# Kernel optimization log

Measured on AMD Instinct MI355X. Metric: run time of the kernel, lower is better.

The kernel has to match this reference:

```python
"""Two-layer interleaved hybrid decoder trunk (causal).

Layer i uses token mixer (i mod 2) alone, followed by a dense SwiGLU channel mixer
and a gated per-layer input embedding:
  mixer 0: Mamba-2 SSD (grouped B/C, depthwise causal conv on x/B/C, chunked scan,
           SiLU-gated group RMSNorm)
  mixer 1: dilated sliding-window attention, three head groups with (window, dilation)
           = (128,1), (512,4), (2048,16), keys gathered by stride, QK-norm, ALiBi,
           per-head outputs of the three groups merged by their softmax denominators.
Inputs:  x (BATCH, SEQ, D_MODEL) f32, p (DEPTH, BATCH, SEQ, 256) f32, plus weights.
Output:  (BATCH, SEQ, D_MODEL).
"""
import math
import jax, jax.numpy as jnp
from jax import lax

D_MODEL = 1024
BATCH = 4
SEQ = 4096
DEPTH = 2

N_MIXERS = 2
N_MAMBA_LAYERS = (DEPTH + 1) // 2
N_ATTN_LAYERS = DEPTH // 2

SSM_EXPAND = 2
D_INNER = SSM_EXPAND * D_MODEL
SSM_HEAD_DIM = 64
SSM_HEADS = D_INNER // SSM_HEAD_DIM
SSM_GROUPS = 4
SSM_HEADS_PER_GROUP = SSM_HEADS // SSM_GROUPS
SSM_STATE = 128
CONV_WIDTH = 4
SSD_CHUNK = 128
CONV_DIM = D_INNER + 2 * SSM_GROUPS * SSM_STATE
IN_PROJ_DIM = 2 * D_INNER + 2 * SSM_GROUPS * SSM_STATE + SSM_HEADS

ATT_HEAD_DIM = 64
ATT_HEADS = D_MODEL // ATT_HEAD_DIM
DIL_PATTERNS = ((128, 1), (512, 4), (2048, 16))
N_DIL_GROUPS = len(DIL_PATTERNS)
QKV_DIM = N_DIL_GROUPS * 3 * ATT_HEADS * ATT_HEAD_DIM

FFN_HIDDEN = ((-(-8 * D_MODEL // 3) + 255) // 256) * 256

PLE_DIM = 256

NORM_EPS = 1e-6


def rmsnorm(x, gain):
    xf = x.astype(jnp.float32)
    y = xf * lax.rsqrt(jnp.mean(xf * xf, axis=-1, keepdims=True) + NORM_EPS)
    return (y * gain.astype(jnp.float32)).astype(x.dtype)


def causal_depthwise_conv(u, w, bias):
    k_width, chans = w.shape
    out = lax.conv_general_dilated(
        u, w[:, None, :].astype(u.dtype), window_strides=(1,),
        padding=[(k_width - 1, 0)], dimension_numbers=("NWC", "WIO", "NWC"),
        feature_group_count=chans)
    return out + bias.astype(u.dtype)


def ssd_chunked(x, dt, a, bm, cm):
    """Mamba-2 state-space duality, chunked form.
    x: (B, T, H, P), dt: (B, T, H), a: (H,) negative, bm/cm: (B, T, G, N)."""
    f32 = jnp.float32
    b, t = x.shape[:2]
    nc, cl = t // SSD_CHUNK, SSD_CHUNK
    g, hg = SSM_GROUPS, SSM_HEADS_PER_GROUP
    xs = (x.astype(f32) * dt[..., None]).reshape(b, nc, cl, g, hg, SSM_HEAD_DIM)
    a_dt = (dt * a).reshape(b, nc, cl, g, hg).transpose(0, 1, 3, 4, 2)
    a_cs = jnp.cumsum(a_dt, axis=-1)
    bc = bm.astype(f32).reshape(b, nc, cl, g, SSM_STATE)
    cc = cm.astype(f32).reshape(b, nc, cl, g, SSM_STATE)
    causal = jnp.tril(jnp.ones((cl, cl), dtype=bool))
    seg = a_cs[..., :, None] - a_cs[..., None, :]
    lmat = jnp.exp(jnp.where(causal, seg, -jnp.inf))
    cb = jnp.einsum("bclgn,bcsgn->bcgls", cc, bc)
    y_diag = jnp.einsum("bcgls,bcghls,bcsghp->bclghp", cb, lmat, xs)
    decay = jnp.exp(a_cs[..., -1:] - a_cs)
    states = jnp.einsum("bclgn,bcghl,bclghp->bcghpn", bc, decay, xs)
    chunk_decay = jnp.exp(a_cs[..., -1])

    def step(carry, inp):
        st, dec = inp
        return carry * dec[..., None, None] + st, carry

    init = jnp.zeros((b, g, hg, SSM_HEAD_DIM, SSM_STATE), f32)
    _, prev = lax.scan(step, init, (jnp.moveaxis(states, 1, 0), jnp.moveaxis(chunk_decay, 1, 0)))
    prev = jnp.moveaxis(prev, 0, 1)
    y_off = jnp.einsum("bclgn,bcghpn,bcghl->bclghp", cc, prev, jnp.exp(a_cs))
    return (y_diag + y_off).reshape(b, t, SSM_HEADS, SSM_HEAD_DIM)


def mamba2_mixer(h, w_in, conv_w, conv_b, dt_bias, a_log, d_skip, norm_w, w_out):
    b, t, _ = h.shape
    zxbcdt = h @ w_in.astype(h.dtype)
    z = zxbcdt[..., :D_INNER]
    xbc = zxbcdt[..., D_INNER:D_INNER + CONV_DIM]
    dt_raw = zxbcdt[..., D_INNER + CONV_DIM:]
    xbc = jax.nn.silu(causal_depthwise_conv(xbc, conv_w, conv_b))
    xs = xbc[..., :D_INNER]
    bm = xbc[..., D_INNER:D_INNER + SSM_GROUPS * SSM_STATE].reshape(b, t, SSM_GROUPS, SSM_STATE)
    cm = xbc[..., D_INNER + SSM_GROUPS * SSM_STATE:].reshape(b, t, SSM_GROUPS, SSM_STATE)
    dt = jax.nn.softplus(dt_raw.astype(jnp.float32) + dt_bias.astype(jnp.float32))
    a = -jnp.exp(a_log.astype(jnp.float32))
    xh = xs.reshape(b, t, SSM_HEADS, SSM_HEAD_DIM)
    y = ssd_chunked(xh, dt, a, bm, cm)
    y = y + xh.astype(jnp.float32) * d_skip.astype(jnp.float32)[:, None]
    y = y.reshape(b, t, D_INNER) * jax.nn.silu(z.astype(jnp.float32))
    y = rmsnorm(y.reshape(b, t, SSM_GROUPS, -1), norm_w.reshape(SSM_GROUPS, -1)).reshape(b, t, D_INNER)
    return y.astype(h.dtype) @ w_out.astype(h.dtype)


def alibi_slopes(n_heads):
    return 2.0 ** (-8.0 * jnp.arange(1, n_heads + 1, dtype=jnp.float32) / n_heads)


def dilated_group_attention(q, k, v, window, dilation, slopes):
    """Causal attention to positions t, t-d, t-2d, ..., t-window.
    q/k/v: (B, T, H, E). Keys are gathered by stride (residue classes mod d);
    within a residue class the pattern is a band of width window/d, evaluated in
    blocks of window/d queries against the current and previous key block.
    Returns output (B, T, H, E) and log softmax denominator (B, T, H)."""
    f32 = jnp.float32
    b, t, nh, e = q.shape
    span = window // dilation
    blk = span
    lu = t // dilation
    nb = -(-lu // blk)
    lp = nb * blk

    def to_blocks(arr):
        arr = arr.reshape(b, lu, dilation, nh, e)
        arr = jnp.pad(arr, ((0, 0), (0, lp - lu), (0, 0), (0, 0), (0, 0)))
        return arr.reshape(b, nb, blk, dilation, nh, e)

    qb, kb, vb = to_blocks(q.astype(f32)), to_blocks(k.astype(f32)), to_blocks(v.astype(f32))
    pad_prev = ((0, 0), (1, 0), (0, 0), (0, 0), (0, 0), (0, 0))
    kcat = jnp.concatenate([jnp.pad(kb, pad_prev)[:, :nb], kb], axis=2)
    vcat = jnp.concatenate([jnp.pad(vb, pad_prev)[:, :nb], vb], axis=2)
    scores = jnp.einsum("bnqrhe,bnkrhe->bnrhqk", qb, kcat) * (1.0 / math.sqrt(e))
    qi = jnp.arange(blk)[:, None]
    ki = jnp.arange(2 * blk)[None, :]
    dist = qi + blk - ki
    in_band = (dist >= 0) & (dist <= span)
    key_u = jnp.arange(nb)[:, None] * blk - blk + jnp.arange(2 * blk)[None, :]
    valid = in_band[None] & (key_u >= 0)[:, None, :]
    bias = -slopes[:, None, None] * (dilation * dist).astype(f32)[None]
    logits = jnp.where(valid[None, :, None, None], scores + bias[None, None, None], -jnp.inf)
    lse = jax.nn.logsumexp(logits, axis=-1)
    probs = jnp.exp(logits - lse[..., None])
    out = jnp.einsum("bnrhqk,bnkrhe->bnqrhe", probs, vcat)
    out = out.reshape(b, lp, dilation, nh, e)[:, :lu].reshape(b, t, nh, e)
    lse = lse.transpose(0, 1, 4, 2, 3).reshape(b, lp, dilation, nh)[:, :lu].reshape(b, t, nh)
    return out, lse


def dilated_attention_mixer(h, w_qkv, q_gain, k_gain, w_o):
    b, t, _ = h.shape
    qkv = (h @ w_qkv.astype(h.dtype)).reshape(b, t, N_DIL_GROUPS, 3, ATT_HEADS, ATT_HEAD_DIM)
    q = rmsnorm(qkv[:, :, :, 0], q_gain)
    k = rmsnorm(qkv[:, :, :, 1], k_gain)
    v = qkv[:, :, :, 2]
    slopes = alibi_slopes(ATT_HEADS)
    outs, lses = [], []
    for g, (window, dilation) in enumerate(DIL_PATTERNS):
        o_g, l_g = dilated_group_attention(q[:, :, g], k[:, :, g], v[:, :, g], window, dilation, slopes)
        outs.append(o_g)
        lses.append(l_g)
    alpha = jax.nn.softmax(jnp.stack(lses), axis=0)
    o = jnp.einsum("gbth,gbthe->bthe", alpha, jnp.stack(outs))
    return o.reshape(b, t, ATT_HEADS * ATT_HEAD_DIM).astype(h.dtype) @ w_o.astype(h.dtype)


def swiglu(h, w_gate, w_up, w_down):
    return (jax.nn.silu(h @ w_gate.astype(h.dtype)) * (h @ w_up.astype(h.dtype))) @ w_down.astype(h.dtype)


def setup_inputs(seed: int = 0) -> dict:
    key = jax.random.key(seed)
    ks = jax.random.split(key, 24)
    f32 = jnp.float32

    def nrm(k, shape, scale):
        return jax.random.normal(k, shape, f32) * scale

    nm, na = N_MAMBA_LAYERS, N_ATTN_LAYERS
    dt0 = jnp.exp(jax.random.uniform(ks[8], (nm, SSM_HEADS), f32, math.log(1e-3), math.log(1e-1)))
    return {
        "x": nrm(ks[0], (BATCH, SEQ, D_MODEL), 1.0),
        "p": nrm(ks[1], (DEPTH, BATCH, SEQ, PLE_DIM), 1.0),
        "norm_mix": 1.0 + nrm(ks[2], (DEPTH, D_MODEL), 0.02),
        "norm_ffn": 1.0 + nrm(ks[3], (DEPTH, D_MODEL), 0.02),
        "ssm_w_in": nrm(ks[4], (nm, D_MODEL, IN_PROJ_DIM), D_MODEL ** -0.5),
        "ssm_conv_w": nrm(ks[5], (nm, CONV_WIDTH, CONV_DIM), CONV_WIDTH ** -0.5),
        "ssm_conv_b": nrm(ks[6], (nm, CONV_DIM), 0.02),
        "ssm_dt_bias": dt0 + jnp.log(-jnp.expm1(-dt0)),
        "ssm_a_log": jnp.log(jax.random.uniform(ks[9], (nm, SSM_HEADS), f32, 1.0, 16.0)),
        "ssm_d_skip": 1.0 + nrm(ks[10], (nm, SSM_HEADS), 0.1),
        "ssm_norm_w": 1.0 + nrm(ks[11], (nm, D_INNER), 0.02),
        "ssm_w_out": nrm(ks[12], (nm, D_INNER, D_MODEL), D_INNER ** -0.5),
        "att_w_qkv": nrm(ks[13], (na, D_MODEL, QKV_DIM), D_MODEL ** -0.5),
        "att_q_norm": 1.0 + nrm(ks[14], (na, ATT_HEAD_DIM), 0.02),
        "att_k_norm": 1.0 + nrm(ks[15], (na, ATT_HEAD_DIM), 0.02),
        "att_w_o": nrm(ks[16], (na, ATT_HEADS * ATT_HEAD_DIM, D_MODEL), (ATT_HEADS * ATT_HEAD_DIM) ** -0.5),
        "ffn_w_gate": nrm(ks[17], (DEPTH, D_MODEL, FFN_HIDDEN), D_MODEL ** -0.5),
        "ffn_w_up": nrm(ks[18], (DEPTH, D_MODEL, FFN_HIDDEN), D_MODEL ** -0.5),
        "ffn_w_down": nrm(ks[19], (DEPTH, FFN_HIDDEN, D_MODEL), FFN_HIDDEN ** -0.5),
        "ple_w_proj": nrm(ks[20], (DEPTH, PLE_DIM, D_MODEL), PLE_DIM ** -0.5),
        "ple_w_gate": nrm(ks[21], (DEPTH, D_MODEL, D_MODEL), D_MODEL ** -0.5),
    }


def reference(x, p, norm_mix, norm_ffn, ssm_w_in, ssm_conv_w, ssm_conv_b, ssm_dt_bias,
              ssm_a_log, ssm_d_skip, ssm_norm_w, ssm_w_out, att_w_qkv, att_q_norm,
              att_k_norm, att_w_o, ffn_w_gate, ffn_w_up, ffn_w_down, ple_w_proj, ple_w_gate):
    for i in range(DEPTH):
        j = i // N_MIXERS
        h = rmsnorm(x, norm_mix[i])
        if i % N_MIXERS == 0:
            mix = mamba2_mixer(h, ssm_w_in[j], ssm_conv_w[j], ssm_conv_b[j], ssm_dt_bias[j],
                               ssm_a_log[j], ssm_d_skip[j], ssm_norm_w[j], ssm_w_out[j])
        else:
            mix = dilated_attention_mixer(h, att_w_qkv[j], att_q_norm[j], att_k_norm[j], att_w_o[j])
        x = x + mix.astype(x.dtype)
        x = x + swiglu(rmsnorm(x, norm_ffn[i]), ffn_w_gate[i], ffn_w_up[i], ffn_w_down[i]).astype(x.dtype)
        gate = jax.nn.sigmoid((x @ ple_w_gate[i].astype(x.dtype)).astype(jnp.float32))
        ple = (p[i].astype(x.dtype) @ ple_w_proj[i].astype(x.dtype)).astype(jnp.float32)
        x = x + (gate * ple).astype(x.dtype)
    return x
```

## Files before the change

### kernel.hip

```cpp
#include <hip/hip_runtime.h>
#include <cstdio>
#include <cstdint>

#ifndef DUP_PHASE
#define DUP_PHASE 0
#define DUP_N 0
#endif

#define LAS __attribute__((address_space(3)))
#define GAS __attribute__((address_space(1)))
typedef unsigned short bf16_t;
typedef short bf16x8 __attribute__((ext_vector_type(8)));
typedef float f32x4 __attribute__((ext_vector_type(4)));
typedef float f32x2 __attribute__((ext_vector_type(2)));
typedef unsigned u32x4 __attribute__((ext_vector_type(4)));
typedef unsigned u32x2 __attribute__((ext_vector_type(2)));
typedef __bf16 bf16x2_t __attribute__((ext_vector_type(2)));
typedef float f32x16_ __attribute__((ext_vector_type(16)));
typedef float f32x16 __attribute__((ext_vector_type(16)));
typedef short s16x4 __attribute__((ext_vector_type(4)));
typedef short v4i16_t __attribute__((ext_vector_type(4)));

constexpr int M_ = 16384, D_ = 1024, T_ = 4096, NB_ = 4;
constexpr int DIN = 2048, XBC = 3072, INP = 5152;
constexpr int FF = 2816, PLED = 256;
constexpr int QG = 3072, QKVD = 9216;
constexpr float EPS = 1e-6f;
constexpr float LOG2E = 1.4426950408889634f;
constexpr float QSCALE = 0.125f * LOG2E;
constexpr int NWAVES = 8, NTHREADS = 512;

constexpr size_t MiB = 1u << 20;
constexpr size_t WS_CTL = 0, CTL_ZERO_BYTES = 64 * 1024;
constexpr size_t WS_SS = 1 * MiB;
constexpr size_t WS_DT = 2 * MiB;
constexpr size_t WS_GN = 4 * MiB;
constexpr size_t WS_LSE = 6 * MiB;
constexpr size_t WS_WDT = 7 * MiB;
constexpr size_t WS_W = 8 * MiB;
constexpr size_t W_XBC = WS_W;
constexpr size_t W_Z = W_XBC + (size_t)3072 * 1024 * 2;
constexpr size_t W_OUT = W_Z + (size_t)2048 * 1024 * 2;
constexpr size_t W_GU0 = W_OUT + (size_t)1024 * 2048 * 2;
constexpr size_t W_D0 = W_GU0 + (size_t)5632 * 1024 * 2;
constexpr size_t W_PG0 = W_D0 + (size_t)1024 * 2816 * 2;
constexpr size_t W_PP0 = W_PG0 + (size_t)1024 * 1024 * 2;
constexpr size_t W_GU1 = W_PP0 + (size_t)1024 * 256 * 2;
constexpr size_t W_D1 = W_GU1 + (size_t)5632 * 1024 * 2;
constexpr size_t W_QKV = W_D1 + (size_t)1024 * 2816 * 2;
constexpr size_t W_O = W_QKV + (size_t)9216 * 1024 * 2;
constexpr size_t W_PG1 = W_O + (size_t)1024 * 1024 * 2;
constexpr size_t W_PP1 = W_PG1 + (size_t)1024 * 1024 * 2;
constexpr size_t W_END = W_PP1 + (size_t)1024 * 256 * 2;
static_assert(W_GU1 >= 40 * MiB, "layer-0 weights must cover the V buffer");
static_assert(W_END == 80 * MiB, "weight map");
constexpr size_t WS_XB = 80 * MiB;
constexpr size_t WS_BIG = 112 * MiB;
constexpr size_t WS_AUX = 208 * MiB;
constexpr size_t WS_PB = 240 * MiB;
constexpr size_t WS_END = 256 * MiB;

struct QKVSet { bf16_t* q; bf16_t* k; bf16_t* v; };
__device__ __forceinline__ QKVSet qkv_set(unsigned char* ws, float* out, int which) {
    QKVSet r;
    if (which == 0) { bf16_t* B = (bf16_t*)(ws + WS_BIG); r.q = B; r.k = B + (size_t)16 * MiB; r.v = B + (size_t)32 * MiB; }
    else { r.q = (bf16_t*)(ws + WS_XB); r.k = (bf16_t*)out + (size_t)16 * MiB; r.v = (bf16_t*)(ws + WS_W); }
    return r;
}

__device__ __forceinline__ unsigned cvtpk(float lo, float hi) { f32x2 v = {lo, hi}; bf16x2_t b = __builtin_convertvector(v, bf16x2_t); return __builtin_bit_cast(unsigned, b); }
__device__ __forceinline__ float bflo(unsigned w) { return __uint_as_float(w << 16); }
__device__ __forceinline__ float bfhi(unsigned w) { return __uint_as_float(w & 0xffff0000u); }
__device__ __forceinline__ float fast_exp2(float x) { return __builtin_amdgcn_exp2f(x); }
__device__ __forceinline__ float fast_rcp(float x) { return __builtin_amdgcn_rcpf(x); }
__device__ __forceinline__ float sigmoidf_(float x) { return fast_rcp(1.f + fast_exp2(-x * LOG2E)); }
__device__ __forceinline__ float siluf_(float x) { return x * sigmoidf_(x); }
__device__ __forceinline__ float wave_sum(float v) {
#pragma unroll
    for (int o = 1; o < 64; o <<= 1) v += __shfl_xor(v, o);
    return v;
}
__device__ __forceinline__ float rstd_ss(const float* SS, int row) {
    const f32x4* p = (const f32x4*)(SS + (size_t)row * 16);
    const f32x4 a = p[0], b = p[1], c = p[2], d = p[3];
    const float s = ((a.x + a.y) + (a.z + a.w)) + ((b.x + b.y) + (b.z + b.w)) + ((c.x + c.y) + (c.z + c.w)) + ((d.x + d.y) + (d.z + d.w));
    return rsqrtf(s * (1.f / 1024.f) + EPS);
}
#define LDS_WAIT() asm volatile("s_waitcnt lgkmcnt(0)" ::: "memory")
__device__ __forceinline__ unsigned off_b(unsigned row, unsigned ch) { return 256u * row + 16u * (ch ^ (((row & 3) << 2) | ((row >> 2) & 3))); }

namespace pg8 {
constexpr int BM = 256, BK = 64, HALF = 128, HTB = HALF * BK * 2, STAGE_BYTES = 8 * HTB, NXCD = 8, WGM = 8;
__host__ __device__ __forceinline__ int lds_byte(int r, int c) { const int st = (r >> 4) * 2 + (c >> 5), rr = r & 15, cc = c & 31, ob = rr * 64 + cc * 2; return st * 1024 + (ob ^ (((ob >> 9) & 1) << 5)); }
__host__ __device__ __forceinline__ void stage_rc(int b, int& R, int& C) { const int st = b / 1024, sb = b % 1024, swz = sb ^ (((sb >> 9) & 1) << 5); R = (st >> 1) * 16 + swz / 64; C = (st & 1) * 32 + (swz % 64) / 2; }
__host__ __device__ __forceinline__ int perm32(int rho) { const int n = rho >> 4, i = rho & 15; return 8 * (i >> 2) + 4 * n + (i & 3); }

struct Unit { int pm, pn; };
struct Gemm { const bf16_t* A; const bf16_t* Bt; int M, N, K, lda; };

struct StaticOrder {
    int nM, nN, nwg, G, c;
    __host__ __device__ void init(int M, int N, int G_, int c_) { nM = M / BM; nN = N / BM; nwg = nM * nN; G = G_; c = c_; }
    __host__ __device__ bool next(int i, Unit& u) const {
        const long L = (long)i * G + c; if (L >= nwg) return false;
        int wgid = (int)L; { const int q = nwg / NXCD, r = nwg % NXCD, xcd = wgid % NXCD, off = wgid / NXCD; wgid = (xcd < r ? xcd * (q + 1) : r * (q + 1) + (xcd - r) * q) + off; }
        const int nig = WGM * nN, gid = wgid / nig, fm = gid * WGM, gsz = (nM - fm) < WGM ? (nM - fm) : WGM;
        u.pm = fm + ((wgid % nig) % gsz); u.pn = (wgid % nig) / gsz; return true;
    }
};

template <class Epi, class Sched, bool ALIGN_EPI = true, bool SP2 = true>
__device__ __forceinline__ void gemm_phase(LAS unsigned char* lds, const int tid, const Gemm g, const Sched& S, const Epi& E) {
    const int wid = __builtin_amdgcn_readfirstlane(tid >> 6), lane = tid & 63, wr = wid >> 2, wc = wid & 3, fr = lane & 15, fq = lane >> 4;
    const int K = g.K, nt = K / BK, lda = g.lda;
    unsigned voffA[2], voffB[2];
#pragma unroll
    for (int i = 0; i < 2; ++i) { int R, C; stage_rc(tid * 16 + i * 8192, R, C); const int Rb = Epi::PERM ? ((R & ~31) + perm32(R & 31)) : R;
        voffA[i] = (unsigned)(R * lda + C) * 2u; voffB[i] = (unsigned)(Rb * K + C) * 2u; }
    const size_t kstep = (size_t)(BK * 2);
    const size_t hstepA = (size_t)HALF * lda * 2, hstepB = (size_t)HALF * K * 2;
    const size_t tstepA = 2 * hstepA, tstepB = 2 * hstepB;
    const unsigned ldsw = (unsigned)wid * 1024u;
    const int aoff = lds_byte(wr * 64 + fr, fq * 8), boff = lds_byte(wc * 32 + fr, fq * 8);
#define PG8_SA(b, h) (((b) * 2 + (h)) * HTB)
#define PG8_SB(b, h) ((4 + (b) * 2 + (h)) * HTB)
#define PG8_STAGE(bufoff, gbase, voff) do { _Pragma("unroll") for (int _i = 0; _i < 2; ++_i) \
        __builtin_amdgcn_global_load_lds((const unsigned*)((const char*)(gbase) + (voff)[_i]), (LAS unsigned*)(lds + (bufoff) + ldsw + _i * 8192), 16, 0, 0); } while (0)
#define PG8_LDA(dst, b, h) do { _Pragma("unroll") for (int m = 0; m < 4; ++m) _Pragma("unroll") for (int k = 0; k < 2; ++k) dst[m][k] = *(const LAS bf16x8*)(lds + PG8_SA(b, h) + aoff + m * 2048 + k * 1024); } while (0)
#define PG8_LDB(dst, b, h) do { _Pragma("unroll") for (int n = 0; n < 2; ++n) _Pragma("unroll") for (int k = 0; k < 2; ++k) dst[n][k] = *(const LAS bf16x8*)(lds + PG8_SB(b, h) + boff + n * 2048 + k * 1024); } while (0)
#define PG8_MMA(ai, bj, At, Bt) do { __builtin_amdgcn_s_setprio(1); _Pragma("unroll") for (int m = 0; m < 4; ++m) _Pragma("unroll") for (int n = 0; n < 2; ++n) _Pragma("unroll") for (int k = 0; k < 2; ++k) \
        acc[ai][bj][m][n] = __builtin_amdgcn_mfma_f32_16x16x32_bf16(Bt[n][k], At[m][k], acc[ai][bj][m][n], 0, 0, 0); __builtin_amdgcn_s_setprio(0); } while (0)
#define PG8_WAIT_V(n) asm volatile("s_waitcnt vmcnt(" #n ")" ::: "memory")
#define PG8_WAIT_L(n) asm volatile("s_waitcnt lgkmcnt(" #n ")" ::: "memory")
#define PG8_BAR __builtin_amdgcn_s_barrier()
#define PG8_SCHED __builtin_amdgcn_sched_barrier(0)
    Unit cur, nxt; int ui = 0;
    if (!S.next(0, cur)) return;
    f32x4 acc[2][2][4][2];
#pragma unroll
    for (int a = 0; a < 2; ++a)
#pragma unroll
        for (int b = 0; b < 2; ++b)
#pragma unroll
            for (int m = 0; m < 4; ++m)
#pragma unroll
                for (int n = 0; n < 2; ++n) acc[a][b][m][n] = (f32x4){0.f, 0.f, 0.f, 0.f};
    bf16x8 At[4][2], B0[2][2], B1[2][2];
    const char* cA = (const char*)g.A + (size_t)cur.pm * tstepA; const char* cB = (const char*)g.Bt + (size_t)cur.pn * tstepB;
    if constexpr (Epi::SEG) E.unit_begin(cur, ui, tid);
    if constexpr (SP2) {
        PG8_STAGE(PG8_SB(0, 0), cB, voffB); PG8_STAGE(PG8_SB(0, 1), cB + hstepB, voffB); PG8_STAGE(PG8_SA(0, 0), cA, voffA); PG8_STAGE(PG8_SA(0, 1), cA + hstepA, voffA);
        if (wr == 1) PG8_BAR;
        PG8_WAIT_V(2); PG8_BAR;
        PG8_STAGE(PG8_SB(1, 0), cB + kstep, voffB); PG8_STAGE(PG8_SA(1, 0), cA + kstep, voffA); PG8_STAGE(PG8_SB(1, 1), cB + hstepB + kstep, voffB);
        PG8_WAIT_V(6); PG8_BAR;
    } else {
        PG8_STAGE(PG8_SB(0, 0), cB, voffB); PG8_STAGE(PG8_SA(0, 0), cA, voffA); PG8_STAGE(PG8_SB(0, 1), cB + hstepB, voffB); PG8_STAGE(PG8_SA(0, 1), cA + hstepA, voffA);
        if (wr == 1) PG8_BAR;
        PG8_WAIT_V(4); PG8_BAR;
        PG8_STAGE(PG8_SB(1, 0), cB + kstep, voffB); PG8_STAGE(PG8_SA(1, 0), cA + kstep, voffA); PG8_STAGE(PG8_SB(1, 1), cB + hstepB + kstep, voffB);
        PG8_WAIT_V(6); PG8_BAR;
    }
    for (;;) {
        const bool has_next = S.next(ui + 1, nxt);
        const char* nA = has_next ? (const char*)g.A + (size_t)nxt.pm * tstepA : cA; const char* nB = has_next ? (const char*)g.Bt + (size_t)nxt.pn * tstepB : cB;
#pragma clang loop unroll(disable)
        for (int t = 0; t < nt; t += 2) {
            if constexpr (Epi::SEG) { if (t && (t & 7) == 0) { PG8_SCHED; E.seg_scale(acc, (t >> 3) - 1, ui, wr, fr); PG8_SCHED; } }
            const bool last = (t == nt - 2);
            const char* a1 = cA + (size_t)(t + 1) * kstep;
            const char* a2 = last ? nA : cA + (size_t)(t + 2) * kstep; const char* b2 = last ? nB : cB + (size_t)(t + 2) * kstep;
            const char* a3 = a2 + kstep; const char* b3 = b2 + kstep;
            if constexpr (SP2) {
            PG8_LDB(B0, 0, 0); PG8_LDB(B1, 0, 1); PG8_SCHED; PG8_LDA(At, 0, 0); PG8_STAGE(PG8_SA(1, 1), a1 + hstepA, voffA);
            PG8_WAIT_V(8); PG8_WAIT_L(0); PG8_BAR; PG8_MMA(0, 0, At, B0); PG8_MMA(0, 1, At, B1); PG8_BAR; PG8_SCHED;
            PG8_LDA(At, 0, 1); PG8_STAGE(PG8_SB(0, 0), b2, voffB); PG8_STAGE(PG8_SB(0, 1), b2 + hstepB, voffB); PG8_STAGE(PG8_SA(0, 0), a2, voffA);
            PG8_WAIT_V(8); PG8_WAIT_L(0); PG8_BAR; PG8_MMA(1, 0, At, B0); PG8_MMA(1, 1, At, B1); PG8_BAR; PG8_SCHED;
            PG8_LDB(B0, 1, 0); PG8_LDB(B1, 1, 1); PG8_SCHED; PG8_LDA(At, 1, 0); PG8_STAGE(PG8_SA(0, 1), a2 + hstepA, voffA);
            PG8_WAIT_V(8); PG8_WAIT_L(0); PG8_BAR; PG8_MMA(0, 0, At, B0); PG8_MMA(0, 1, At, B1); PG8_BAR; PG8_SCHED;
            PG8_LDA(At, 1, 1); PG8_STAGE(PG8_SB(1, 0), b3, voffB); PG8_STAGE(PG8_SB(1, 1), b3 + hstepB, voffB); PG8_STAGE(PG8_SA(1, 0), a3, voffA);
            PG8_WAIT_V(8); PG8_WAIT_L(0); PG8_BAR; PG8_MMA(1, 0, At, B0); PG8_MMA(1, 1, At, B1); PG8_BAR; PG8_SCHED;
            } else {
            PG8_LDB(B0, 0, 0); PG8_SCHED; PG8_LDA(At, 0, 0); PG8_STAGE(PG8_SA(1, 1), a1 + hstepA, voffA);
            PG8_WAIT_L(8); PG8_BAR; PG8_WAIT_L(0); PG8_MMA(0, 0, At, B0); PG8_BAR; PG8_SCHED;
            PG8_LDB(B1, 0, 1); PG8_STAGE(PG8_SB(0, 0), b2, voffB);
            PG8_BAR; PG8_WAIT_L(0); PG8_MMA(0, 1, At, B1); PG8_BAR;
            PG8_LDA(At, 0, 1); PG8_STAGE(PG8_SA(0, 0), a2, voffA);
            PG8_BAR; PG8_WAIT_L(0); PG8_MMA(1, 0, At, B0); PG8_BAR; PG8_SCHED;
            PG8_STAGE(PG8_SB(0, 1), b2 + hstepB, voffB);
            PG8_WAIT_V(6); PG8_BAR; PG8_MMA(1, 1, At, B1); PG8_BAR;
            PG8_LDB(B0, 1, 0); PG8_SCHED; PG8_LDA(At, 1, 0); PG8_STAGE(PG8_SA(0, 1), a2 + hstepA, voffA);
            PG8_WAIT_L(8); PG8_BAR; PG8_WAIT_L(0); PG8_MMA(0, 0, At, B0); PG8_BAR; PG8_SCHED;
            PG8_LDB(B1, 1, 1); PG8_STAGE(PG8_SB(1, 0), b3, voffB);
            PG8_BAR; PG8_WAIT_L(0); PG8_MMA(0, 1, At, B1); PG8_BAR;
            PG8_LDA(At, 1, 1); PG8_STAGE(PG8_SA(1, 0), a3, voffA);
            PG8_BAR; PG8_WAIT_L(0); PG8_MMA(1, 0, At, B0); PG8_BAR; PG8_SCHED;
            PG8_STAGE(PG8_SB(1, 1), b3 + hstepB, voffB);
            PG8_WAIT_V(6); PG8_BAR; PG8_MMA(1, 1, At, B1); PG8_BAR;
            }
        }
        if constexpr (ALIGN_EPI) { if (wr == 0) PG8_BAR; }
        if constexpr (Epi::SEG) { PG8_SCHED; E.seg_scale(acc, 3, ui, wr, fr); PG8_SCHED; }
        E(acc, cur, wr, wc, fr, fq);
        if (!has_next) break;
#pragma unroll
        for (int a = 0; a < 2; ++a)
#pragma unroll
            for (int b = 0; b < 2; ++b)
#pragma unroll
                for (int m = 0; m < 4; ++m)
#pragma unroll
                    for (int n = 0; n < 2; ++n) acc[a][b][m][n] = (f32x4){0.f, 0.f, 0.f, 0.f};
        cur = nxt; cA = nA; cB = nB; ++ui;
        if constexpr (Epi::SEG) E.unit_begin(cur, ui, tid);
        if constexpr (ALIGN_EPI) { if (wr == 1) PG8_BAR; }
    }
    PG8_WAIT_V(0);
    if constexpr (!ALIGN_EPI) { if (wr == 0) PG8_BAR; }
    PG8_BAR;
#undef PG8_SA
#undef PG8_SB
#undef PG8_STAGE
#undef PG8_LDA
#undef PG8_LDB
#undef PG8_MMA
#undef PG8_WAIT_V
#undef PG8_WAIT_L
#undef PG8_BAR
#undef PG8_SCHED
}

typedef f32x4 Acc[2][2][4][2];
__device__ __forceinline__ void rs_fill(const float* SS, int pm, LAS float* tab, int wr, int wc, int fr, int fq) {
    const int tid = (wr * 4 + wc) * 64 + fq * 16 + fr;
    if (tid < 256) tab[tid] = rstd_ss(SS, pm * BM + tid);
    asm volatile("s_waitcnt lgkmcnt(0)" ::: "memory");
    __builtin_amdgcn_s_barrier();
    asm volatile("" ::: "memory");
}

struct EpiStore {
    static constexpr bool PERM = true, SEG = false;
    bf16_t* O; int ldc; const float* SS; LAS float* tab;
    __device__ __forceinline__ void operator()(const Acc& acc, const Unit& u, int wr, int wc, int fr, int fq) const {
        if (SS) rs_fill(SS, u.pm, tab, wr, wc, fr, fq);
#pragma unroll
        for (int ai = 0; ai < 2; ++ai)
#pragma unroll
            for (int m = 0; m < 4; ++m) {
                const int row = u.pm * BM + ai * HALF + wr * 64 + m * 16 + fr;
                const float rs = SS ? tab[ai * HALF + wr * 64 + m * 16 + fr] : 1.f;
                bf16_t* rowp = O + (size_t)row * ldc + u.pn * BM + wc * 32 + 8 * fq;
#pragma unroll
                for (int bj = 0; bj < 2; ++bj) {
                    const f32x4 v0 = acc[ai][bj][m][0] * rs, v1 = acc[ai][bj][m][1] * rs;
                    u32x4 w; w.x = cvtpk(v0[0], v0[1]); w.y = cvtpk(v0[2], v0[3]); w.z = cvtpk(v1[0], v1[1]); w.w = cvtpk(v1[2], v1[3]);
                    *(u32x4*)(rowp + bj * HALF) = w;
                }
                asm volatile("" ::: "memory");
            }
    }
};
struct EpiZ {
    static constexpr bool PERM = true, SEG = false;
    bf16_t* Y; const float* SS; float* GN; LAS float* tab;
    __device__ __forceinline__ void operator()(const Acc& acc, const Unit& u, int wr, int wc, int fr, int fq) const {
        rs_fill(SS, u.pm, tab, wr, wc, fr, fq);
#pragma unroll
        for (int ai = 0; ai < 2; ++ai)
#pragma unroll
            for (int m = 0; m < 4; ++m) {
                const int row = u.pm * BM + ai * HALF + wr * 64 + m * 16 + fr;
                const float rs = tab[ai * HALF + wr * 64 + m * 16 + fr];
                bf16_t* rowp = Y + (size_t)row * XBC + u.pn * BM + wc * 32 + 8 * fq;
                float ssum = 0.f;
#pragma unroll
                for (int bj = 0; bj < 2; ++bj) {
                    const u32x4 yv = *(const u32x4*)(rowp + bj * HALF);
                    const f32x4 z0 = acc[ai][bj][m][0] * rs, z1 = acc[ai][bj][m][1] * rs;
                    float o[8];
                    o[0] = bflo(yv.x) * siluf_(z0[0]); o[1] = bfhi(yv.x) * siluf_(z0[1]); o[2] = bflo(yv.y) * siluf_(z0[2]); o[3] = bfhi(yv.y) * siluf_(z0[3]);
                    o[4] = bflo(yv.z) * siluf_(z1[0]); o[5] = bfhi(yv.z) * siluf_(z1[1]); o[6] = bflo(yv.w) * siluf_(z1[2]); o[7] = bfhi(yv.w) * siluf_(z1[3]);
#pragma unroll
                    for (int j = 0; j < 8; ++j) ssum += o[j] * o[j];
                    u32x4 w; w.x = cvtpk(o[0], o[1]); w.y = cvtpk(o[2], o[3]); w.z = cvtpk(o[4], o[5]); w.w = cvtpk(o[6], o[7]);
                    *(u32x4*)(rowp + bj * HALF) = w;
                }
                ssum += __shfl_xor(ssum, 16); ssum += __shfl_xor(ssum, 32);
                if (fq == 0) GN[(size_t)row * 32 + u.pn * 4 + wc] = ssum;
                asm volatile("" ::: "memory");
            }
    }
};
template <bool GATE, bool FINAL, bool SEG_ = false> struct EpiRes {
    static constexpr bool PERM = true, SEG = SEG_;
    float* xout; const bf16_t* xin; bf16_t* xb; float* SS; const bf16_t* ple;
    const float* GN; LAS float* seg;
    __device__ __forceinline__ void unit_begin(const Unit& u, int ui, int tid) const {
        if (tid < 256) {
            const f32x4* gp = (const f32x4*)(GN + (size_t)(u.pm * BM + tid) * 32);
            float sg[4];
#pragma unroll
            for (int g = 0; g < 4; ++g) { const f32x4 a = gp[2 * g], b = gp[2 * g + 1]; asm volatile("" ::: "memory"); sg[g] = rsqrtf((((a[0] + a[1]) + (a[2] + a[3])) + ((b[0] + b[1]) + (b[2] + b[3]))) * (1.f / 512.f) + EPS); }
            f32x4 o; o[0] = sg[0] / sg[1]; o[1] = sg[1] / sg[2]; o[2] = sg[2] / sg[3]; o[3] = sg[3];
            *(LAS f32x4*)(seg + ((ui & 1) * 256 + tid) * 4) = o;
        }
    }
    __device__ __forceinline__ void seg_scale(Acc& acc, int sgi, int ui, int wr, int fr) const {
#pragma unroll
        for (int ai = 0; ai < 2; ++ai)
#pragma unroll
            for (int m = 0; m < 4; ++m) { const float f = seg[((ui & 1) * 256 + ai * HALF + wr * 64 + m * 16 + fr) * 4 + sgi];
#pragma unroll
                for (int bj = 0; bj < 2; ++bj)
#pragma unroll
                    for (int n = 0; n < 2; ++n) acc[ai][bj][m][n] *= f; }
    }
    __device__ __forceinline__ void operator()(const Acc& acc, const Unit& u, int wr, int wc, int fr, int fq) const {
#pragma unroll
        for (int ai = 0; ai < 2; ++ai)
#pragma unroll
            for (int m = 0; m < 4; ++m) {
                const int row = u.pm * BM + ai * HALF + wr * 64 + m * 16 + fr;
                const size_t rb = (size_t)row * D_ + u.pn * BM + wc * 32 + 8 * fq;
                float ssum = 0.f;
#pragma unroll
                for (int bj = 0; bj < 2; ++bj) {
                    const size_t off = rb + bj * HALF;
                    const u32x4 xo = *(const u32x4*)(xin + off);
                    f32x4 a0 = acc[ai][bj][m][0], a1 = acc[ai][bj][m][1];
                    if (GATE) { const u32x4 pv = *(const u32x4*)(ple + off);
                        a0[0] = sigmoidf_(a0[0]) * bflo(pv.x); a0[1] = sigmoidf_(a0[1]) * bfhi(pv.x); a0[2] = sigmoidf_(a0[2]) * bflo(pv.y); a0[3] = sigmoidf_(a0[3]) * bfhi(pv.y);
                        a1[0] = sigmoidf_(a1[0]) * bflo(pv.z); a1[1] = sigmoidf_(a1[1]) * bfhi(pv.z); a1[2] = sigmoidf_(a1[2]) * bflo(pv.w); a1[3] = sigmoidf_(a1[3]) * bfhi(pv.w); }
                    f32x4 x0, x1;
                    x0[0] = bflo(xo.x) + a0[0]; x0[1] = bfhi(xo.x) + a0[1]; x0[2] = bflo(xo.y) + a0[2]; x0[3] = bfhi(xo.y) + a0[3];
                    x1[0] = bflo(xo.z) + a1[0]; x1[1] = bfhi(xo.z) + a1[1]; x1[2] = bflo(xo.w) + a1[2]; x1[3] = bfhi(xo.w) + a1[3];
                    ssum += ((x0[0] * x0[0] + x0[1] * x0[1]) + (x0[2] * x0[2] + x0[3] * x0[3])) + ((x1[0] * x1[0] + x1[1] * x1[1]) + (x1[2] * x1[2] + x1[3] * x1[3]));
                    if (FINAL) { *(f32x4*)(xout + off) = x0; *(f32x4*)(xout + off + 4) = x1; }
                    else { u32x4 w; w.x = cvtpk(x0[0], x0[1]); w.y = cvtpk(x0[2], x0[3]); w.z = cvtpk(x1[0], x1[1]); w.w = cvtpk(x1[2], x1[3]); *(u32x4*)(xb + off) = w; }
                }
                ssum += __shfl_xor(ssum, 16); ssum += __shfl_xor(ssum, 32);
                if (SS && fq == 0) SS[(size_t)row * 16 + u.pn * 4 + wc] = ssum;
                if (m & 1) asm volatile("" ::: "memory");
            }
    }
};
struct EpiGU {
    static constexpr bool PERM = true, SEG = false;
    bf16_t* H; const float* SS; LAS float* tab;
    __device__ __forceinline__ void operator()(const Acc& acc, const Unit& u, int wr, int wc, int fr, int fq) const {
        rs_fill(SS, u.pm, tab, wr, wc, fr, fq);
#pragma unroll
        for (int ai = 0; ai < 2; ++ai)
#pragma unroll
            for (int m = 0; m < 4; ++m) {
                const int row = u.pm * BM + ai * HALF + wr * 64 + m * 16 + fr;
                const float rs = tab[ai * HALF + wr * 64 + m * 16 + fr];
                float o[8];
#pragma unroll
                for (int n = 0; n < 2; ++n) {
                    const f32x4 gq = acc[ai][0][m][n] * rs, uq = acc[ai][1][m][n] * rs;
#pragma unroll
                    for (int j = 0; j < 4; ++j) o[4 * n + j] = siluf_(gq[j]) * uq[j];
                }
                u32x4 w; w.x = cvtpk(o[0], o[1]); w.y = cvtpk(o[2], o[3]); w.z = cvtpk(o[4], o[5]); w.w = cvtpk(o[6], o[7]);
                *(u32x4*)(H + (size_t)row * FF + u.pn * HALF + wc * 32 + 8 * fq) = w;
                asm volatile("" ::: "memory");
            }
    }
};
struct EpiQKV {
    static constexpr bool PERM = true, SEG = false;
    bf16_t* Oq; long dk, dv; const float* SS; const float* qg; const float* kg; LAS float* tab;
    __device__ __forceinline__ void operator()(const Acc& acc, const Unit& u, int wr, int wc, int fr, int fq) const {
        const int tid = (wr * 4 + wc) * 64 + fq * 16 + fr;
        f32x4 s0, s1, s2, s3;
        if (tid < 256) { const f32x4* p = (const f32x4*)(SS + (size_t)(u.pm * BM + tid) * 16); s0 = p[0]; s1 = p[1]; s2 = p[2]; s3 = p[3]; }
        const int type = u.pn >> 2;
        bf16_t* O = Oq + ((type == 1) ? dk : (type == 2) ? dv : 0l);
        f32x4 gn[2][2];
        const float* gp = (type == 0) ? qg : kg;
#pragma unroll
        for (int bj = 0; bj < 2; ++bj)
#pragma unroll
            for (int n = 0; n < 2; ++n) gn[bj][n] = (type < 2) ? *(const f32x4*)(gp + 32 * bj + 8 * fq + 4 * n) : (f32x4){1.f, 1.f, 1.f, 1.f};
        float f[8];
        if (type < 2) {
#pragma unroll
            for (int i = 0; i < 8; ++i) { const int ai = i >> 2, m = i & 3; f32x4 q = acc[ai][0][m][0] * acc[ai][0][m][0];
                q += acc[ai][0][m][1] * acc[ai][0][m][1]; q += acc[ai][1][m][0] * acc[ai][1][m][0]; q += acc[ai][1][m][1] * acc[ai][1][m][1];
                f[i] = (q[0] + q[1]) + (q[2] + q[3]); }
#pragma unroll
            for (int i = 0; i < 8; ++i) f[i] += __shfl_xor(f[i], 16);
#pragma unroll
            for (int i = 0; i < 8; ++i) f[i] += __shfl_xor(f[i], 32);
        }
        if (tid < 256) { const float s = ((s0.x + s0.y) + (s0.z + s0.w)) + ((s1.x + s1.y) + (s1.z + s1.w)) + ((s2.x + s2.y) + (s2.z + s2.w)) + ((s3.x + s3.y) + (s3.z + s3.w));
            tab[tid] = rsqrtf(s * (1.f / 1024.f) + EPS); }
        asm volatile("s_waitcnt lgkmcnt(0)" ::: "memory");
        __builtin_amdgcn_s_barrier();
        asm volatile("" ::: "memory");
#pragma unroll
        for (int i = 0; i < 8; ++i) { const float rs = tab[(i >> 2) * HALF + wr * 64 + (i & 3) * 16 + fr];
            if (type < 2) { float rr = rs * rsqrtf(rs * rs * f[i] * (1.f / 64.f) + EPS); if (type == 0) rr *= QSCALE; f[i] = rr; } else f[i] = rs; }
#pragma unroll
        for (int ai = 0; ai < 2; ++ai)
#pragma unroll
            for (int m = 0; m < 4; ++m) {
                const int row = u.pm * BM + ai * HALF + wr * 64 + m * 16 + fr;
                const float rr = f[ai * 4 + m];
                bf16_t* rowp = O + (size_t)row * D_ + (u.pn & 3) * BM + wc * 64 + 8 * fq;
#pragma unroll
                for (int bj = 0; bj < 2; ++bj) {
                    const f32x4 v0 = acc[ai][bj][m][0] * gn[bj][0] * rr, v1 = acc[ai][bj][m][1] * gn[bj][1] * rr;
                    u32x4 w; w.x = cvtpk(v0[0], v0[1]); w.y = cvtpk(v0[2], v0[3]); w.z = cvtpk(v1[0], v1[1]); w.w = cvtpk(v1[2], v1[3]);
                    *(u32x4*)(rowp + bj * 32) = w;
                }
                if (m & 1) asm volatile("" ::: "memory");
            }
    }
};
}

#define XB_TMO      128
#define XB_XCNT(j)  (256  + 64 * (j))
#define XB_XSUB(j)  (1280 + 64 * (j))
#define XB_XGEN(j)  (2304 + 64 * (j))
#define XB_TOP      3328
#define XB_TOPGEN   3392
#define XCD_BAR_WORDS 3456
#define XB_SPIN_CAP (1u << 20)
__device__ __forceinline__ unsigned xb_ld(unsigned* p)              { return __hip_atomic_load(p, __ATOMIC_RELAXED, __HIP_MEMORY_SCOPE_AGENT); }
__device__ __forceinline__ unsigned xb_add(unsigned* p, unsigned v) { return __hip_atomic_fetch_add(p, v, __ATOMIC_RELAXED, __HIP_MEMORY_SCOPE_AGENT); }
__device__ __forceinline__ unsigned xb_xcc_id() { return (unsigned)__builtin_amdgcn_s_getreg((3 << 11) | 20) & 0xFu; }
#define XB_SPIN(cond, bar) do { unsigned _sp = 0; while (cond) { __builtin_amdgcn_s_sleep(1); \
    if ((++_sp & 255u) == 0u) { if (xb_ld(&(bar)[XB_TMO])) break; if (_sp > XB_SPIN_CAP) { atomicAdd(&(bar)[XB_TMO], 1u); break; } } } } while (0)
struct XcdBarrier { unsigned* bar; unsigned x; volatile LAS unsigned* st; };
__device__ __forceinline__ XcdBarrier xcd_barrier_post(unsigned* bar, volatile LAS unsigned* st) {
    XcdBarrier b; b.bar = bar; b.x = xb_xcc_id(); b.st = st;
    if (threadIdx.x == 0) (void)xb_add(&bar[XB_XCNT(b.x)], 1u);
    return b;
}
__device__ __forceinline__ void xcd_barrier_complete(unsigned* bar, unsigned x, unsigned& nloc, unsigned& nx) {
    const unsigned G = gridDim.x * gridDim.y * gridDim.z;
    unsigned sum, cnt, mine, sp = 0u;
    for (;;) {
        sum = 0u; cnt = 0u; mine = 0u;
#pragma unroll
        for (unsigned j = 0; j < 16; ++j) { const unsigned c = xb_ld(&bar[XB_XCNT(j)]); sum += c; cnt += (c > 0u) ? 1u : 0u; mine = (j == x) ? c : mine; }
        if (sum == G) break;
        __builtin_amdgcn_s_sleep(1);
        if ((++sp & 255u) == 0u) { if (xb_ld(&bar[XB_TMO])) break; if (sp > XB_SPIN_CAP) { atomicAdd(&bar[XB_TMO], 1u); break; } }
    }
    nloc = mine > 0u ? mine : 1u; nx = cnt > 0u ? cnt : 1u;
}
__device__ __forceinline__ void xcd_barrier(const XcdBarrier& b, unsigned& epoch) {
    asm volatile("s_waitcnt vmcnt(0)" ::: "memory");
    __syncthreads();
    if (threadIdx.x == 0) {
        unsigned* bar = b.bar;
        __builtin_amdgcn_s_waitcnt(0);
        unsigned nloc = b.st[0], nx = b.st[1];
        if (nloc == 0u) { xcd_barrier_complete(bar, b.x, nloc, nx); b.st[0] = nloc; b.st[1] = nx; }
        const unsigned old = xb_add(&bar[XB_XSUB(b.x)], 1u);
        if ((old + 1u) % nloc == 0u) {
            __builtin_amdgcn_fence(__ATOMIC_RELEASE, "agent");
            asm volatile("s_waitcnt vmcnt(0)" ::: "memory");
            const unsigned og = xb_add(&bar[XB_TOP], 1u);
            if ((og + 1u) % nx == 0u) xb_add(&bar[XB_TOPGEN], 1u);
        }
        XB_SPIN(xb_ld(&bar[XB_TOPGEN]) <= epoch, bar);
        __builtin_amdgcn_fence(__ATOMIC_ACQUIRE, "agent");
        asm volatile("s_waitcnt vmcnt(0)" ::: "memory");
    }
    ++epoch;
    __syncthreads();
}

constexpr int RING_BYTES = 131072;
constexpr int LDS_BYTES = 163840;
constexpr int LDSCTL_OFF = LDS_BYTES - 128, MISC_OFF = LDSCTL_OFF;

struct Args { const float* in[21]; float* out; unsigned char* ws; int ph_lo, ph_hi; };
enum { I_X = 0, I_P, I_NMIX, I_NFFN, I_WIN, I_CW, I_CB, I_DTB, I_ALOG, I_DSKIP, I_SNW, I_WOUT, I_WQKV, I_QN, I_KN, I_WO, I_FG, I_FU, I_FD, I_PP, I_PG };

struct Frame {
    LAS unsigned char* lds;
    int tid, lane, wave;
    const Args& a;
    __device__ __forceinline__ Frame(const Args& a_) : a(a_) {}
};

struct WDesc { const float* src; const float* src2; const float* gain; bf16_t* dst; int ld, K, nslots, mode, colbase; };
constexpr int NWMAT = 13;
__device__ __forceinline__ WDesc wdesc(const Frame& F, int mi) {
    WDesc w; w.src2 = nullptr; w.gain = nullptr; w.mode = 0; w.colbase = 0;
    unsigned char* ws = F.a.ws;
    switch (mi) {
    case 0: w.src = F.a.in[I_WIN]; w.ld = INP; w.K = 1024; w.nslots = 3072; w.colbase = 2048; w.gain = F.a.in[I_NMIX]; w.dst = (bf16_t*)(ws + W_XBC); break;
    case 1: w.src = F.a.in[I_WIN]; w.ld = INP; w.K = 1024; w.nslots = 2048; w.colbase = 0; w.gain = F.a.in[I_NMIX]; w.dst = (bf16_t*)(ws + W_Z); break;
    case 2: w.src = F.a.in[I_WOUT]; w.ld = 1024; w.K = 2048; w.nslots = 1024; w.gain = F.a.in[I_SNW]; w.dst = (bf16_t*)(ws + W_OUT); break;
    case 3: w.src = F.a.in[I_FG]; w.src2 = F.a.in[I_FU]; w.ld = FF; w.K = 1024; w.nslots = 5632; w.mode = 1; w.gain = F.a.in[I_NFFN]; w.dst = (bf16_t*)(ws + W_GU0); break;
    case 4: w.src = F.a.in[I_FG] + (size_t)1024 * FF; w.src2 = F.a.in[I_FU] + (size_t)1024 * FF; w.ld = FF; w.K = 1024; w.nslots = 5632; w.mode = 1; w.gain = F.a.in[I_NFFN] + 1024; w.dst = (bf16_t*)(ws + W_GU1); break;
    case 5: w.src = F.a.in[I_FD]; w.ld = 1024; w.K = FF; w.nslots = 1024; w.dst = (bf16_t*)(ws + W_D0); break;
    case 6: w.src = F.a.in[I_FD] + (size_t)FF * 1024; w.ld = 1024; w.K = FF; w.nslots = 1024; w.dst = (bf16_t*)(ws + W_D1); break;
    case 7: w.src = F.a.in[I_WQKV]; w.ld = QKVD; w.K = 1024; w.nslots = QKVD; w.mode = 2; w.gain = F.a.in[I_NMIX] + 1024; w.dst = (bf16_t*)(ws + W_QKV); break;
    case 8: w.src = F.a.in[I_WO]; w.ld = 1024; w.K = 1024; w.nslots = 1024; w.dst = (bf16_t*)(ws + W_O); break;
    case 9: w.src = F.a.in[I_PG]; w.ld = 1024; w.K = 1024; w.nslots = 1024; w.dst = (bf16_t*)(ws + W_PG0); break;
    case 10: w.src = F.a.in[I_PG] + (size_t)1024 * 1024; w.ld = 1024; w.K = 1024; w.nslots = 1024; w.dst = (bf16_t*)(ws + W_PG1); break;
    case 11: w.src = F.a.in[I_PP]; w.ld = 1024; w.K = 256; w.nslots = 1024; w.dst = (bf16_t*)(ws + W_PP0); break;
    default: w.src = F.a.in[I_PP] + (size_t)256 * 1024; w.ld = 1024; w.K = 256; w.nslots = 1024; w.dst = (bf16_t*)(ws + W_PP1); break;
    }
    return w;
}
__device__ __forceinline__ void cvt_item(const WDesc& w, int item, LAS float* scr, int lane) {
    const int nkb = w.K / 64, sb = item / nkb, kb = item % nkb, slot0 = sb * 32, k0 = kb * 64;
    const float* src = w.src; int col0;
    if (w.mode == 0) col0 = w.colbase + slot0;
    else if (w.mode == 1) { const int tile = slot0 >> 8, t = slot0 & 255; if (t < 128) col0 = tile * 128 + t; else { src = w.src2; col0 = tile * 128 + t - 128; } }
    else { const int g = slot0 / QG, r = slot0 % QG, tile = r >> 8, t = r & 255, bj = t >> 7, wc = (t & 127) >> 5; col0 = g * QG + tile * 256 + 64 * wc + 32 * bj; }
    float tv[32];
#pragma unroll
    for (int i = 0; i < 32; ++i) { const int kk = 2 * i + (lane >> 5); tv[i] = src[(size_t)(k0 + kk) * w.ld + col0 + (lane & 31)]; }
    if (w.gain) {
#pragma unroll
        for (int i = 0; i < 32; ++i) tv[i] *= w.gain[k0 + 2 * i + (lane >> 5)];
    }
#pragma unroll
    for (int i = 0; i < 32; ++i) scr[(2 * i + (lane >> 5)) * 33 + (lane & 31)] = tv[i];
    LDS_WAIT(); asm volatile("" ::: "memory");
    const int c = lane & 7;
#pragma unroll
    for (int j = 0; j < 4; ++j) { const int n = (lane >> 3) + 8 * j; const LAS float* s = scr + (8 * c) * 33 + n;
        u32x4 o; o.x = cvtpk(s[0 * 33], s[1 * 33]); o.y = cvtpk(s[2 * 33], s[3 * 33]); o.z = cvtpk(s[4 * 33], s[5 * 33]); o.w = cvtpk(s[6 * 33], s[7 * 33]);
        *(u32x4*)(w.dst + (size_t)(slot0 + n) * w.K + k0 + 8 * c) = o; }
    LDS_WAIT(); asm volatile("" ::: "memory");
}
__device__ __forceinline__ void cvt_flat(const Frame& F, const float* src, bf16_t* dst, size_t n8, int first_bid = 0) {
    if ((int)blockIdx.x < first_bid) return;
    for (size_t i = (size_t)((int)blockIdx.x - first_bid) * NTHREADS + F.tid; i < n8; i += (size_t)((int)gridDim.x - first_bid) * NTHREADS) {
        const f32x4 a = *(const f32x4*)(src + i * 8), b = *(const f32x4*)(src + i * 8 + 4);
        u32x4 w; w.x = cvtpk(a[0], a[1]); w.y = cvtpk(a[2], a[3]); w.z = cvtpk(b[0], b[1]); w.w = cvtpk(b[2], b[3]);
        *(u32x4*)(dst + i * 8) = w;
    }
}
__device__ __forceinline__ void p0_prologue(const Frame& F) {
    LAS float* scr = (LAS float*)(F.lds + F.wave * 16384);
    const int gw = (int)blockIdx.x * NWAVES + F.wave, NGW = (int)gridDim.x * NWAVES;
    int base = 0;
    for (int mi = 0; mi < NWMAT; ++mi) {
        const WDesc w = wdesc(F, mi);
        const int nit = (w.nslots / 32) * (w.K / 64);
        int first = (gw - (base % NGW) + NGW) % NGW;
        for (int it = first; it < nit; it += NGW) cvt_item(w, it, scr, F.lane);
        base += nit;
    }
    const float* x = F.a.in[I_X]; bf16_t* XB = (bf16_t*)(F.a.ws + WS_XB); float* SS = (float*)(F.a.ws + WS_SS);
    for (int row = gw; row < M_; row += NGW) {
        const f32x4* xr = (const f32x4*)(x + (size_t)row * D_) + F.lane;
        f32x4 v[4]; float s = 0.f;
#pragma unroll
        for (int j = 0; j < 4; ++j) { v[j] = xr[64 * j]; s += (v[j].x * v[j].x + v[j].y * v[j].y) + (v[j].z * v[j].z + v[j].w * v[j].w); }
        s = wave_sum(s);
        u32x2* o8 = (u32x2*)(XB + (size_t)row * D_) + F.lane;
#pragma unroll
        for (int j = 0; j < 4; ++j) { u32x2 w; w.x = cvtpk(v[j].x, v[j].y); w.y = cvtpk(v[j].z, v[j].w); o8[64 * j] = w; }
        if (F.lane < 16) SS[(size_t)row * 16 + F.lane] = (F.lane == 0) ? s : 0.f;
    }
    bf16_t* WH = (bf16_t*)(F.a.ws + WS_WDT); bf16_t* WL = WH + 32 * 1024;
    for (int i = (int)blockIdx.x * NTHREADS + F.tid; i < 1024 * 32; i += (int)gridDim.x * NTHREADS) { const int k = i >> 5, j = i & 31;
        const float v = F.a.in[I_WIN][(size_t)k * INP + 5120 + j] * F.a.in[I_NMIX][k];
        const unsigned hi = cvtpk(v, 0.f) & 0xffffu; const float r = v - __uint_as_float(hi << 16);
        WH[j * 1024 + k] = (bf16_t)hi; WL[j * 1024 + k] = (bf16_t)(cvtpk(r, 0.f) & 0xffffu); }
}

constexpr int CBT_TILE_ELEMS = 64 * 16;
__device__ __forceinline__ void p2_conv_dt(const Frame& F) {
    const bf16_t* BIG = (const bf16_t*)(F.a.ws + WS_BIG); bf16_t* BC = (bf16_t*)(F.a.ws + WS_AUX); bf16_t* CBT = (bf16_t*)F.a.out;
    const float* cw = F.a.in[I_CW]; const float* cb = F.a.in[I_CB];
    LAS unsigned char* L = F.lds;
    const int tid = F.tid, lane = F.lane, wave = F.wave, ql = lane & 31, hh = lane >> 5;
    for (int job = (int)blockIdx.x; job < NB_ * 32 * 4; job += (int)gridDim.x) {
        const int g = job & 3, c = (job >> 2) & 31, b = job >> 7;
        const size_t r0 = (size_t)b * T_ + (size_t)c * 128;
#pragma unroll 2
        for (int i = 0; i < 8; ++i) {
            const int idx = tid + 512 * i, row = idx >> 5, cc = idx & 31, isC = cc >> 4, ch = cc & 15;
            const int xcol = 2048 + isC * 512 + g * 128 + ch * 8, t = c * 128 + row;
            float a[8];
            { const f32x4 b0 = *(const f32x4*)(cb + xcol), b1 = *(const f32x4*)(cb + xcol + 4);
              a[0] = b0[0]; a[1] = b0[1]; a[2] = b0[2]; a[3] = b0[3]; a[4] = b1[0]; a[5] = b1[1]; a[6] = b1[2]; a[7] = b1[3]; }
#pragma unroll
            for (int k = 0; k < 4; ++k) {
                if (t - 3 + k >= 0) {
                    const u32x4 r = *(const u32x4*)(BIG + (r0 + row - 3 + k) * XBC + xcol);
                    const f32x4 w0 = *(const f32x4*)(cw + k * XBC + xcol), w1 = *(const f32x4*)(cw + k * XBC + xcol + 4);
                    a[0] += w0[0] * bflo(r.x); a[1] += w0[1] * bfhi(r.x); a[2] += w0[2] * bflo(r.y); a[3] += w0[3] * bfhi(r.y);
                    a[4] += w1[0] * bflo(r.z); a[5] += w1[1] * bfhi(r.z); a[6] += w1[2] * bflo(r.w); a[7] += w1[3] * bfhi(r.w);
                }
            }
#pragma unroll
            for (int j = 0; j < 8; ++j) a[j] = siluf_(a[j]);
            u32x4 w; w.x = cvtpk(a[0], a[1]); w.y = cvtpk(a[2], a[3]); w.z = cvtpk(a[4], a[5]); w.w = cvtpk(a[6], a[7]);
            *(LAS u32x4*)(L + isC * 32768 + off_b(row, ch)) = w;
        }
        __syncthreads();
#pragma unroll 1
        for (int ti = wave; ti < 10; ti += 8) {
            const int lt = (ti >= 6) ? 3 : (ti >= 3) ? 2 : (ti >= 1) ? 1 : 0, st = ti - lt * (lt + 1) / 2;
            f32x16_ S;
#pragma unroll
            for (int i = 0; i < 16; ++i) S[i] = 0.f;
#pragma unroll
            for (int ks = 0; ks < 8; ++ks) { const bf16x8 av = *(const LAS bf16x8*)(L + off_b(32 * st + ql, 2 * ks + hh)); const bf16x8 cv = *(const LAS bf16x8*)(L + 32768 + off_b(32 * lt + ql, 2 * ks + hh));
                S = __builtin_amdgcn_mfma_f32_32x32x16_bf16(av, cv, S, 0, 0, 0); }
            u32x4 w0, w1;
            w0.x = cvtpk(S[0], S[1]); w0.y = cvtpk(S[2], S[3]); w0.z = cvtpk(S[4], S[5]); w0.w = cvtpk(S[6], S[7]);
            w1.x = cvtpk(S[8], S[9]); w1.y = cvtpk(S[10], S[11]); w1.z = cvtpk(S[12], S[13]); w1.w = cvtpk(S[14], S[15]);
            bf16_t* dst = CBT + ((size_t)job * 10 + ti) * CBT_TILE_ELEMS + lane * 16;
            *(u32x4*)dst = w0; *(u32x4*)(dst + 8) = w1;
        }
        { const unsigned blk = (lane >> 4) & 1, q4 = (lane & 15) >> 2, p4 = lane & 3;
          bf16_t* fb = BC + (size_t)job * 32768 + lane * 8;
#pragma unroll
          for (int i = 0; i < 4; ++i) { const int f = wave + 8 * i, n8 = f >> 3, k8 = f & 7;
              const s16x4 t0 = __builtin_bit_cast(s16x4, __builtin_amdgcn_ds_read_tr16_b64_v4i16((LAS v4i16_t*)(L + off_b(16 * k8 + 8 * hh + q4, 4 * n8 + 2 * blk + (p4 >> 1)) + 8 * (p4 & 1))));
              const s16x4 t1 = __builtin_bit_cast(s16x4, __builtin_amdgcn_ds_read_tr16_b64_v4i16((LAS v4i16_t*)(L + off_b(16 * k8 + 8 * hh + 4 + q4, 4 * n8 + 2 * blk + (p4 >> 1)) + 8 * (p4 & 1))));
              const bf16x8 bfr = __builtin_shufflevector(t0, t1, 0, 1, 2, 3, 4, 5, 6, 7);
              *(bf16x8*)(fb + f * 512) = bfr;
              const u32x2 clo = *(const LAS u32x2*)(L + 32768 + off_b(32 * n8 + ql, 2 * k8) + 8 * hh), chi = *(const LAS u32x2*)(L + 32768 + off_b(32 * n8 + ql, 2 * k8 + 1) + 8 * hh);
              const u32x4 cfr = {clo.x, clo.y, chi.x, chi.y};
              *(u32x4*)(fb + 16384 + f * 512) = cfr; } }
        __syncthreads();
    }
    __syncthreads();
    const float* x = F.a.in[I_X]; const bf16_t* WH = (const bf16_t*)(F.a.ws + WS_WDT); const bf16_t* WL = WH + 32 * 1024; float* DT = (float*)(F.a.ws + WS_DT);
    const int kq = F.wave & 3, isub = F.wave >> 2;
    LAS float* part = (LAS float*)F.lds;
    for (int it2 = (int)blockIdx.x; it2 < M_ / 64; it2 += (int)gridDim.x) {
        const int item = it2 * 2 + isub;
        const float* xr = x + (size_t)(item * 32 + ql) * D_ + kq * 256 + 8 * hh;
        const bf16_t* whp = WH + ql * 1024 + kq * 256 + 8 * hh; const bf16_t* wlp = WL + ql * 1024 + kq * 256 + 8 * hh;
        f32x16_ acc;
#pragma unroll
        for (int i = 0; i < 16; ++i) acc[i] = 0.f;
        float ssq = 0.f;
#pragma unroll 8
        for (int ks = 0; ks < 16; ++ks) {
            const f32x4 a0 = *(const f32x4*)(xr + 16 * ks), a1 = *(const f32x4*)(xr + 16 * ks + 4);
            ssq += (a0[0] * a0[0] + a0[1] * a0[1]) + (a0[2] * a0[2] + a0[3] * a0[3]) + (a1[0] * a1[0] + a1[1] * a1[1]) + (a1[2] * a1[2] + a1[3] * a1[3]);
            u32x4 ah, al;
            ah.x = cvtpk(a0[0], a0[1]); ah.y = cvtpk(a0[2], a0[3]); ah.z = cvtpk(a1[0], a1[1]); ah.w = cvtpk(a1[2], a1[3]);
            al.x = cvtpk(a0[0] - bflo(ah.x), a0[1] - bfhi(ah.x)); al.y = cvtpk(a0[2] - bflo(ah.y), a0[3] - bfhi(ah.y));
            al.z = cvtpk(a1[0] - bflo(ah.z), a1[1] - bfhi(ah.z)); al.w = cvtpk(a1[2] - bflo(ah.w), a1[3] - bfhi(ah.w));
            const bf16x8 bh = *(const bf16x8*)(whp + 16 * ks), bl = *(const bf16x8*)(wlp + 16 * ks);
            acc = __builtin_amdgcn_mfma_f32_32x32x16_bf16(__builtin_bit_cast(bf16x8, ah), bh, acc, 0, 0, 0);
            acc = __builtin_amdgcn_mfma_f32_32x32x16_bf16(__builtin_bit_cast(bf16x8, ah), bl, acc, 0, 0, 0);
            acc = __builtin_amdgcn_mfma_f32_32x32x16_bf16(__builtin_bit_cast(bf16x8, al), bh, acc, 0, 0, 0);
        }
        LAS float* mine = part + ((isub * 4 + kq) * 17) * 64 + F.lane;
#pragma unroll
        for (int i = 0; i < 16; ++i) mine[i * 64] = acc[i];
        mine[16 * 64] = ssq;
        __syncthreads();
        if (kq == 0) {
            const LAS float* p0 = part + (isub * 4 * 17) * 64 + F.lane;
            float ss = 0.f;
#pragma unroll
            for (int q = 0; q < 4; ++q) ss += p0[(q * 17 + 16) * 64];
            ss += __shfl_xor(ss, 32);
            const float rstd = rsqrtf(ss * (1.f / 1024.f) + EPS), bias = F.a.in[I_DTB][ql];
#pragma unroll
            for (int r = 0; r < 16; ++r) { const int rr = (r & 3) + 8 * (r >> 2) + 4 * hh;
                const float a = (p0[r * 64] + p0[(17 + r) * 64]) + (p0[(34 + r) * 64] + p0[(51 + r) * 64]);
                const float v = a * __shfl(rstd, rr) + bias;
                DT[(size_t)(item * 32 + rr) * 32 + ql] = v > 20.f ? v : log1pf(__expf(v)); }
        }
        __syncthreads();
    }
}

constexpr int VP = 192;
__device__ __forceinline__ float xhalf_max(float m) { auto rr = __builtin_amdgcn_permlane32_swap(__float_as_uint(m), __float_as_uint(m), false, false); return fmaxf(__uint_as_float(rr[0]), __uint_as_float(rr[1])); }

__device__ __forceinline__ void att_scores(const bf16x8 (&kf)[4], const bf16x8 (&qf)[4], int ti, int ql, int hh, float slope2, float& mx, float& lsum, f32x16& o0, f32x16& o1, u32x4 (&pw)[2]) {
    const int dbase = 128 - 32 * ti + ql - 4 * hh;
    const float b0 = -slope2 * (float)dbase - mx;
    f32x16 sa;
#pragma unroll
    for (int i = 0; i < 16; ++i) sa[i] = b0;
#pragma unroll
    for (int s = 0; s < 4; ++s) sa = __builtin_amdgcn_mfma_f32_32x32x16_bf16(kf[s], qf[s], sa, 0, 0, 0);
#pragma unroll
    for (int i = 0; i < 16; ++i) sa[i] = fmaf(slope2, (float)((i & 3) + 8 * (i >> 2)), sa[i]);
    if (ti <= 0 || ti >= 4) {
#pragma unroll
        for (int i = 0; i < 16; ++i) { const int dist = dbase - ((i & 3) + 8 * (i >> 2)); if ((unsigned)dist > 128u) sa[i] = -3e30f; }
    }
    float rm = fmaxf(fmaxf(sa[0], sa[1]), fmaxf(sa[2], sa[3]));
#pragma unroll
    for (int i = 4; i < 16; i += 4) rm = fmaxf(rm, fmaxf(fmaxf(sa[i], sa[i + 1]), fmaxf(sa[i + 2], sa[i + 3])));
    rm = xhalf_max(rm);
    if (__any(rm > 6.f)) {
        const float sh = (rm > 6.f) ? rm : 0.f, alpha = fast_exp2(-sh);
        mx += sh; lsum *= alpha;
#pragma unroll
        for (int i = 0; i < 16; ++i) { sa[i] -= sh; o0[i] *= alpha; o1[i] *= alpha; }
    }
    float ps = 0.f;
#pragma unroll
    for (int i = 0; i < 16; ++i) { const float pv = fast_exp2(sa[i]); sa[i] = pv; ps += pv; }
    lsum += ps;
#pragma unroll
    for (int s = 0; s < 2; ++s) { pw[s].x = cvtpk(sa[8 * s], sa[8 * s + 1]); pw[s].y = cvtpk(sa[8 * s + 2], sa[8 * s + 3]); pw[s].z = cvtpk(sa[8 * s + 4], sa[8 * s + 5]); pw[s].w = cvtpk(sa[8 * s + 6], sa[8 * s + 7]); }
}
template <int G_> __device__ __forceinline__ void att_mfma2(const Frame& F, const QKVSet qs) {
    constexpr int d = (G_ == 0) ? 1 : (G_ == 1) ? 4 : 16, lu = T_ / d, ntile = lu / 64, nitems = NB_ * 16 * d * ntile;
    const bf16_t* Qb = qs.q; const bf16_t* Kb = qs.k; const bf16_t* Vb = qs.v; bf16_t* OUT = (bf16_t*)(F.a.ws + WS_AUX); float* LSE = (float*)(F.a.ws + WS_LSE);
    const int lane = F.lane, ql = lane & 31, hh = lane >> 5;
    LAS unsigned char* Vs = F.lds + F.wave * 20480;
    LAS float* Os = (LAS float*)(Vs + 6144); LAS float* wtab = (LAS float*)(Vs + 6144 + 32 * 272);
    const int gw = (int)blockIdx.x * NWAVES + F.wave, NGW = (int)gridDim.x * NWAVES;
    const int trb = (4 * hh + ((lane & 15) >> 2)) * VP + (16 * ((lane >> 4) & 1) + 4 * (lane & 3)) * 2;
    for (int item = gw; item < nitems; item += NGW) {
        const int ut = item % ntile; int rest = item / ntile; const int r = rest % d; rest /= d; const int h = rest & 15, b = rest >> 4;
        const int u0 = ut * 64;
        const size_t rowqA = (size_t)b * T_ + (size_t)(u0 + ql) * d + r, rowqB = rowqA + (size_t)32 * d;
        bf16x8 qA[4], qB[4];
#pragma unroll
        for (int s = 0; s < 4; ++s) { qA[s] = *(const bf16x8*)(Qb + rowqA * D_ + h * 64 + 16 * s + 8 * hh); qB[s] = *(const bf16x8*)(Qb + rowqB * D_ + h * 64 + 16 * s + 8 * hh); }
        const float slope2 = fast_exp2(-0.5f * (float)(h + 1)) * (float)d * LOG2E;
        float mxA = 0.f, lsA = 0.f, mxB = 0.f, lsB = 0.f;
        f32x16 oA0, oA1, oB0, oB1;
#pragma unroll
        for (int i = 0; i < 16; ++i) { oA0[i] = 0.f; oA1[i] = 0.f; oB0[i] = 0.f; oB1[i] = 0.f; }
#define ATT_LOAD(TI, KF, VV) do { const int ub_ = u0 - 128 + 32 * (TI); const size_t rowk_ = (size_t)b * T_ + (size_t)(ub_ + ql) * d + r; \
            _Pragma("unroll") for (int s = 0; s < 4; ++s) KF[s] = *(const bf16x8*)(Kb + rowk_ * D_ + h * 64 + 16 * s + 8 * hh); \
            _Pragma("unroll") for (int j = 0; j < 4; ++j) { const size_t rowv_ = (size_t)b * T_ + (size_t)(ub_ + 8 * j + (lane >> 3)) * d + r; VV[j] = *(const u32x4*)(Vb + rowv_ * D_ + h * 64 + (lane & 7) * 8); } } while (0)
#define ATT_TILE2(KF, VV, TI) do { const int i_ = (TI); u32x4 pwA[2], pwB[2]; \
            att_scores(KF, qA, i_, ql, hh, slope2, mxA, lsA, oA0, oA1, pwA); att_scores(KF, qB, i_ - 1, ql, hh, slope2, mxB, lsB, oB0, oB1, pwB); \
            _Pragma("unroll") for (int j = 0; j < 4; ++j) *(LAS u32x4*)(Vs + (8 * j + (lane >> 3)) * VP + (lane & 7) * 16) = VV[j]; \
            _Pragma("unroll") for (int dt = 0; dt < 2; ++dt) _Pragma("unroll") for (int s = 0; s < 2; ++s) { \
                const s16x4 lo = __builtin_bit_cast(s16x4, __builtin_amdgcn_ds_read_tr16_b64_v4i16((LAS v4i16_t*)(Vs + trb + (16 * s) * VP + dt * 64))); \
                const s16x4 hi = __builtin_bit_cast(s16x4, __builtin_amdgcn_ds_read_tr16_b64_v4i16((LAS v4i16_t*)(Vs + trb + (16 * s + 8) * VP + dt * 64))); \
                const bf16x8 vf = __builtin_shufflevector(lo, hi, 0, 1, 2, 3, 4, 5, 6, 7); \
                { if (dt == 0) oA0 = __builtin_amdgcn_mfma_f32_32x32x16_bf16(vf, __builtin_bit_cast(bf16x8, pwA[s]), oA0, 0, 0, 0); else oA1 = __builtin_amdgcn_mfma_f32_32x32x16_bf16(vf, __builtin_bit_cast(bf16x8, pwA[s]), oA1, 0, 0, 0); } \
                { if (dt == 0) oB0 = __builtin_amdgcn_mfma_f32_32x32x16_bf16(vf, __builtin_bit_cast(bf16x8, pwB[s]), oB0, 0, 0, 0); else oB1 = __builtin_amdgcn_mfma_f32_32x32x16_bf16(vf, __builtin_bit_cast(bf16x8, pwB[s]), oB1, 0, 0, 0); } } } while (0)
        const int i0 = (ut >= 2) ? 0 : 4 - 2 * ut;
        bf16x8 k0[4]; u32x4 v0[4];
#pragma unroll 1
        for (int i = i0; i < 6; ++i) {
            ATT_LOAD(i, k0, v0);
            ATT_TILE2(k0, v0, i);
        }
#undef ATT_LOAD
#undef ATT_TILE2
#define ATT_EPI(O0, O1, MX, LS, ROWQ, UQ) do { \
        const float l = LS + __shfl_xor(LS, 32); \
        float wprev = 0.f, wcur, lse_new; \
        if (G_ == 2) { wcur = fast_rcp(l); lse_new = MX + __log2f(l); } \
        else { const float lp = LSE[ROWQ * 16 + h], M2 = fmaxf(lp, MX); const float wp = fast_exp2(lp - M2), wc = fast_exp2(MX - M2), den = wp + wc * l, rden = fast_rcp(den); \
            wprev = wp * rden; wcur = wc * rden; lse_new = M2 + __log2f(den); } \
        _Pragma("unroll") for (int dt = 0; dt < 2; ++dt) _Pragma("unroll") for (int c = 0; c < 4; ++c) { f32x4 v; \
            if (dt == 0) { v[0] = O0[4 * c] * wcur; v[1] = O0[4 * c + 1] * wcur; v[2] = O0[4 * c + 2] * wcur; v[3] = O0[4 * c + 3] * wcur; } \
            else { v[0] = O1[4 * c] * wcur; v[1] = O1[4 * c + 1] * wcur; v[2] = O1[4 * c + 2] * wcur; v[3] = O1[4 * c + 3] * wcur; } \
            *(LAS f32x4*)(Os + ql * 68 + 32 * dt + 8 * c + 4 * hh) = v; } \
        if (hh == 0) wtab[ql] = wprev; \
        _Pragma("unroll") for (int j = 0; j < 4; ++j) { const int qi = 8 * j + (lane >> 3), ch = lane & 7; \
            const f32x4 a = *(const LAS f32x4*)(Os + qi * 68 + ch * 8), c4 = *(const LAS f32x4*)(Os + qi * 68 + ch * 8 + 4); \
            u32x4* pp = (u32x4*)(OUT + ((size_t)b * T_ + (size_t)((UQ) + qi) * d + r) * D_ + h * 64 + ch * 8); \
            float r8[8] = {a[0], a[1], a[2], a[3], c4[0], c4[1], c4[2], c4[3]}; \
            if (G_ != 2) { const float wp = wtab[qi]; const u32x4 pv = *pp; \
                r8[0] += wp * bflo(pv.x); r8[1] += wp * bfhi(pv.x); r8[2] += wp * bflo(pv.y); r8[3] += wp * bfhi(pv.y); r8[4] += wp * bflo(pv.z); r8[5] += wp * bfhi(pv.z); r8[6] += wp * bflo(pv.w); r8[7] += wp * bfhi(pv.w); } \
            u32x4 w; w.x = cvtpk(r8[0], r8[1]); w.y = cvtpk(r8[2], r8[3]); w.z = cvtpk(r8[4], r8[5]); w.w = cvtpk(r8[6], r8[7]); \
            *pp = w; } \
        if (hh == 0) LSE[ROWQ * 16 + h] = lse_new; } while (0)
        ATT_EPI(oA0, oA1, mxA, lsA, rowqA, u0);
        ATT_EPI(oB0, oB1, mxB, lsB, rowqB, u0 + 32);
#undef ATT_EPI
    }
}

template <int YPITCH> __device__ __forceinline__ void p3_ssd_v4(const Frame& F, bf16_t* YO) {
    constexpr int ypitch = YPITCH;
    constexpr int O_IMG = 0, IMG_SET = 24576, O_ARR = 49152, ARR_SET = 1600, O_ST = 52352, ST_SET = 8192, O_ACS = 68736, O_TOT = 85120, O_YP = 85248, O_YA = 89344, O_XR = 89360, XR_W = 2240, O_HALO = 98320, O_YT = 98816;
#define SSD_BAR() do { asm volatile("s_waitcnt lgkmcnt(0)" ::: "memory"); __builtin_amdgcn_s_barrier(); asm volatile("" ::: "memory"); } while (0)
    LAS unsigned char* L = F.lds;
    bf16_t* BIG = (bf16_t*)(F.a.ws + WS_BIG); const bf16_t* BC = (const bf16_t*)(F.a.ws + WS_AUX); const float* DT = (const float*)(F.a.ws + WS_DT);
    const bf16_t* CBT = (const bf16_t*)F.a.out;
    LAS float* acs_all = (LAS float*)(F.lds + O_ACS); LAS float* tot_all = (LAS float*)(F.lds + O_TOT);
    const int tid = F.tid, lane = F.lane, wave = F.wave, ql = lane & 31, hh = lane >> 5;
    LAS float* YoffP = (LAS float*)(L + O_YP); LAS unsigned* yflag = (LAS unsigned*)(L + O_YA);
    for (int u0_ = blockIdx.x; u0_ < 256; u0_ += gridDim.x) {
        const int u = (gridDim.x == 256) ? (((u0_ & 7) + 8 * (u0_ >> 7)) * 16 + ((u0_ >> 3) & 15)) : u0_;
        const int b = u >> 6, h = (u >> 1) & 31, ph = u & 1, g = h >> 3, ch0 = h * 64 + ph * 32;
        const float A_h = -__expf(F.a.in[I_ALOG][h]), D_h = F.a.in[I_DSKIP][h];
        float cwv[4];
#pragma unroll
        for (int k = 0; k < 4; ++k) cwv[k] = F.a.in[I_CW][k * XBC + ch0 + ql];
        const float cbv = F.a.in[I_CB][ch0 + ql];
        f32x16 st;
#pragma unroll
        for (int i = 0; i < 16; ++i) st[i] = 0.f;
        u32x4 fr[8];
        const int ftile = (wave >= 4) ? (wave - 4) : (wave == 0) ? 3 : (wave == 1) ? 0 : (wave == 2) ? 2 : 1;
#define SSD_FLOAD(cc) do { const bf16_t* fp_ = BC + ((size_t)(b * 32 + (cc)) * 4 + g) * 32768 + ((wave >= 4) ? 0 : 16384) + (size_t)ftile * 8 * 512 + lane * 8; \
            _Pragma("unroll") for (int k = 0; k < 8; ++k) fr[k] = *(const u32x4*)(fp_ + k * 512); } while (0)
        u32x4 sx[6]; float dta = 0.f, dtb = 0.f;
        const int wq = wave - 4;
#define SSD_XLOAD(cc) do { const size_t r0_ = (size_t)b * T_ + (size_t)(cc) * 128; \
            _Pragma("unroll") for (int i = 0; i < 3; ++i) { const int j = 16 * i + (lane >> 2); const long grow = (long)r0_ + 32 * wq - 3 + j; \
                const bool inb = (j < 35) && !(wq == 0 && j < 3); sx[i] = inb ? *(const u32x4*)(BIG + grow * XBC + ch0 + (lane & 3) * 8) : (u32x4){0u, 0u, 0u, 0u}; } \
            dta = DT[(r0_ + 2 * lane) * 32 + h]; dtb = DT[(r0_ + 2 * lane + 1) * 32 + h]; } while (0)
        const int lt0 = (wave < 2) ? 3 : (wave == 2) ? 2 : 1, s_lo0 = (wave == 1) ? 2 : 0, s_hi0 = (wave == 0) ? 1 : (wave == 1) ? 3 : (wave == 2) ? 2 : 1;
#define SSD_SLOAD(cc) do { const bf16_t* jb_ = CBT + ((size_t)(b * 32 + (cc)) * 4 + g) * 10 * CBT_TILE_ELEMS + lane * 16; \
            _Pragma("unroll") for (int k = 0; k < 3; ++k) if (s_lo0 + k <= s_hi0) { const bf16_t* sp = jb_ + (size_t)(lt0 * (lt0 + 1) / 2 + s_lo0 + k) * CBT_TILE_ELEMS; sx[2 * k] = *(const u32x4*)sp; sx[2 * k + 1] = *(const u32x4*)(sp + 8); } \
            if (wave == 1) { sx[4] = *(const u32x4*)jb_; sx[5] = *(const u32x4*)(jb_ + 8); } } while (0)
#define SSD_PREP(cc) do { const int sn_ = (cc) & 1; LAS unsigned char* xrw = L + O_XR + wq * XR_W; \
            LAS float* dts_ = (LAS float*)(L + O_ARR + sn_ * ARR_SET); LAS float* ea_ = dts_ + 128; LAS float* wd_ = dts_ + 256; \
              \
            _Pragma("unroll") for (int i = 0; i < 3; ++i) { const int j = 16 * i + (lane >> 2); \
                u32x4 v = sx[i]; if (wq == 0 && j < 3) v = *(const LAS u32x4*)(L + O_HALO + sn_ * 192 + j * 64 + (lane & 3) * 16); \
                if (j < 35) *(LAS u32x4*)(xrw + j * 64 + (lane & 3) * 16) = v; \
                if (wq == 3 && j >= 32 && j < 35) *(LAS u32x4*)(L + O_HALO + (sn_ ^ 1) * 192 + (j - 32) * 64 + (lane & 3) * 16) = v; } \
              \
            { const float e0 = acs_all[(cc) * 128 + 2 * lane], e1 = acs_all[(cc) * 128 + 2 * lane + 1], tot = tot_all[(cc)]; \
              dts_[2 * lane] = dta; dts_[2 * lane + 1] = dtb; ea_[2 * lane] = __expf(e0); ea_[2 * lane + 1] = __expf(e1); \
              wd_[2 * lane] = __expf(tot - e0); wd_[2 * lane + 1] = __expf(tot - e1); if (lane == 0) dts_[384] = __expf(tot); } \
              \
            { _Pragma("unroll 1") for (int k2 = 0; k2 < 2; ++k2) { float xr_[11]; float xcv[8], xsv[8], xwv[8]; \
                  _Pragma("unroll") for (int i = 0; i < 11; ++i) xr_[i] = __uint_as_float((unsigned)*(const LAS bf16_t*)(xrw + (16 * hh + 8 * k2 + i) * 64 + ql * 2) << 16); \
                  _Pragma("unroll") for (int j = 0; j < 8; ++j) { const int jj = 8 * k2 + j; float v = cbv; \
                      _Pragma("unroll") for (int k = 0; k < 4; ++k) v += cwv[k] * xr_[j + k]; \
                      const int l_ = 32 * wq + 16 * hh + jj; xcv[j] = siluf_(v); xsv[j] = xcv[j] * dts_[l_]; xwv[j] = xsv[j] * wd_[l_]; } \
                  u32x4 w0, w1, w2; \
                  w0.x = cvtpk(xcv[0], xcv[1]); w0.y = cvtpk(xcv[2], xcv[3]); w0.z = cvtpk(xcv[4], xcv[5]); w0.w = cvtpk(xcv[6], xcv[7]); \
                  w1.x = cvtpk(xsv[0], xsv[1]); w1.y = cvtpk(xsv[2], xsv[3]); w1.z = cvtpk(xsv[4], xsv[5]); w1.w = cvtpk(xsv[6], xsv[7]); \
                  w2.x = cvtpk(xwv[0], xwv[1]); w2.y = cvtpk(xwv[2], xwv[3]); w2.z = cvtpk(xwv[4], xwv[5]); w2.w = cvtpk(xwv[6], xwv[7]); \
                  const unsigned o = off_b(ql, 4 * wq + 2 * hh + k2); LAS unsigned char* img = L + O_IMG + sn_ * IMG_SET; \
                  *(LAS u32x4*)(img + o) = w1; *(LAS u32x4*)(img + 8192 + o) = w2; *(LAS u32x4*)(img + 16384 + o) = w0; } } } while (0)
        { float da[4], db[4];
#pragma unroll
          for (int k = 0; k < 4; ++k) { const size_t r0_ = (size_t)b * T_ + (size_t)(wave + 8 * k) * 128; da[k] = DT[(r0_ + 2 * lane) * 32 + h]; db[k] = DT[(r0_ + 2 * lane + 1) * 32 + h]; }
#pragma unroll
          for (int k = 0; k < 4; ++k) { const int cc = wave + 8 * k; const float a0 = da[k] * A_h, a1 = db[k] * A_h; float v = a0 + a1;
#pragma unroll
              for (int off = 1; off < 64; off <<= 1) { const float t = __shfl_up(v, off); if (lane >= off) v += t; }
              acs_all[cc * 128 + 2 * lane] = v - a1; acs_all[cc * 128 + 2 * lane + 1] = v; if (lane == 63) tot_all[cc] = v; } }
        if (tid < 48) *(LAS unsigned*)(L + O_HALO + tid * 4) = 0u;
        if (tid == 0) *yflag = 0u;
        SSD_BAR();
        if (wave >= 4) {
#pragma unroll
            for (int s2 = 0; s2 < 2; ++s2) *(LAS u32x4*)(L + O_ST + ((wave - 4) * 2 + s2) * 1024 + lane * 16) = (u32x4){0u, 0u, 0u, 0u};
            SSD_XLOAD(0); SSD_PREP(0); SSD_XLOAD(1);
        } else SSD_SLOAD(0);
        SSD_FLOAD(0);
        SSD_BAR();
        for (int c = 0; c < T_ / 128; ++c) {
            int lane_o = F.lane; asm volatile("" : "+v"(lane_o)); const int lane = lane_o, ql = lane & 31, hh = lane >> 5;
            const int sc = c & 1;
            const size_t row0 = (size_t)b * T_ + (size_t)c * 128;
            LAS unsigned char* img = L + O_IMG + sc * IMG_SET;
            LAS float* dts = (LAS float*)(L + O_ARR + sc * ARR_SET); LAS float* ea = dts + 128; LAS float* acs = acs_all + c * 128;
            if (wave < 4) {
#pragma unroll 1
                for (int pass = 0; pass < 2; ++pass) {
                    if (pass == 1 && wave != 1) break;
                    const int lt = (pass == 1) ? 0 : (wave < 2) ? 3 : (wave == 2) ? 2 : 1;
                    const int s_lo = (pass == 0 && wave == 1) ? 2 : 0;
                    const int s_hi = (pass == 1) ? 0 : (wave == 0) ? 1 : (wave == 1) ? 3 : (wave == 2) ? 2 : 1;
                    f32x16 y;
#pragma unroll
                    for (int i = 0; i < 16; ++i) y[i] = 0.f;
                    if (!(wave == 1 && pass == 0)) {
#pragma unroll
                        for (int kg = 0; kg < 8; ++kg) {
                            const bf16x8 bfv = *(const LAS bf16x8*)(L + O_ST + sc * ST_SET + kg * 1024 + lane * 16);
                            y = __builtin_amdgcn_mfma_f32_32x32x16_bf16(__builtin_bit_cast(bf16x8, fr[kg]), bfv, y, 0, 0, 0);
                            if (kg == 3) __builtin_amdgcn_sched_barrier(0);
                        }
#pragma unroll
                        for (int c4 = 0; c4 < 4; ++c4) { const f32x4 e = *(const LAS f32x4*)(ea + 32 * lt + 8 * c4 + 4 * hh);
                            const u32x2 xv = *(const LAS u32x2*)(img + 16384 + off_b(ql, 4 * lt + c4) + 8 * hh);
                            y[4 * c4] = y[4 * c4] * e[0] + D_h * bflo(xv.x); y[4 * c4 + 1] = y[4 * c4 + 1] * e[1] + D_h * bfhi(xv.x);
                            y[4 * c4 + 2] = y[4 * c4 + 2] * e[2] + D_h * bflo(xv.y); y[4 * c4 + 3] = y[4 * c4 + 3] * e[3] + D_h * bfhi(xv.y); }
                    }
                    const float acs_l = acs[32 * lt + ql];
#pragma unroll
                    for (int k = 0; k < 3; ++k) {
                        const int stl = s_lo + k;
                        if (stl > s_hi) break;
                        const u32x4 w0 = (pass == 1) ? sx[4] : sx[2 * k], w1 = (pass == 1) ? sx[5] : sx[2 * k + 1];
                        f32x16 S;
                        S[0] = bflo(w0.x); S[1] = bfhi(w0.x); S[2] = bflo(w0.y); S[3] = bfhi(w0.y); S[4] = bflo(w0.z); S[5] = bfhi(w0.z); S[6] = bflo(w0.w); S[7] = bfhi(w0.w);
                        S[8] = bflo(w1.x); S[9] = bfhi(w1.x); S[10] = bflo(w1.y); S[11] = bfhi(w1.y); S[12] = bflo(w1.z); S[13] = bfhi(w1.z); S[14] = bflo(w1.w); S[15] = bfhi(w1.w);
#pragma unroll
                        for (int c4 = 0; c4 < 4; ++c4) { const f32x4 as = *(const LAS f32x4*)(acs + 32 * stl + 8 * c4 + 4 * hh);
#pragma unroll
                            for (int j = 0; j < 4; ++j) { const int sidx = 8 * c4 + 4 * hh + j; const bool ok = (stl < lt) || (sidx <= ql);
                                S[4 * c4 + j] = ok ? S[4 * c4 + j] * __expf(acs_l - as[j]) : 0.f; } }
#pragma unroll
                        for (int s2 = 0; s2 < 2; ++s2) {
                            u32x4 wf; wf.x = cvtpk(S[8 * s2], S[8 * s2 + 1]); wf.y = cvtpk(S[8 * s2 + 2], S[8 * s2 + 3]); wf.z = cvtpk(S[8 * s2 + 4], S[8 * s2 + 5]); wf.w = cvtpk(S[8 * s2 + 6], S[8 * s2 + 7]);
                            const int kg = 2 * stl + s2;
                            const u32x2 xlo = *(const LAS u32x2*)(img + off_b(ql, 2 * kg) + 8 * hh), xhi = *(const LAS u32x2*)(img + off_b(ql, 2 * kg + 1) + 8 * hh);
                            const u32x4 xb = {xlo.x, xlo.y, xhi.x, xhi.y};
                            y = __builtin_amdgcn_mfma_f32_32x32x16_bf16(__builtin_bit_cast(bf16x8, wf), __builtin_bit_cast(bf16x8, xb), y, 0, 0, 0);
                        }
                    }
                    if (wave == 1 && pass == 0) {
#pragma unroll
                        for (int r = 0; r < 16; ++r) YoffP[((r & 3) + 8 * (r >> 2) + 4 * hh) * 32 + ql] = y[r];
                        if (lane == 0) __hip_atomic_store(yflag, (unsigned)(c + 1), __ATOMIC_RELAXED, __HIP_MEMORY_SCOPE_WORKGROUP);
                    } else {
                        if (wave == 0) {
                            unsigned spins = 0;
                            while (__hip_atomic_load(yflag, __ATOMIC_RELAXED, __HIP_MEMORY_SCOPE_WORKGROUP) != (unsigned)(c + 1) && ++spins < (1u << 22)) __builtin_amdgcn_s_sleep(1);
                            asm volatile("" ::: "memory");
#pragma unroll
                            for (int r = 0; r < 16; ++r) y[r] += YoffP[((r & 3) + 8 * (r >> 2) + 4 * hh) * 32 + ql];
                        }
                        {
                            LAS unsigned char* yt = L + O_YT + wave * 2048;
#pragma unroll
                            for (int r = 0; r < 16; ++r) *(LAS bf16_t*)(yt + ((r & 3) + 8 * (r >> 2) + 4 * hh) * 64 + ql * 2) = (bf16_t)(cvtpk(y[r], 0.f) & 0xffffu);
#pragma unroll
                            for (int k2 = 0; k2 < 2; ++k2) { const int kk = lane + 64 * k2, li = kk >> 2, c4 = kk & 3;
                                const u32x4 w = *(const LAS u32x4*)(yt + li * 64 + c4 * 16);
                                *(u32x4*)(YO + (row0 + 32 * lt + li) * ypitch + ch0 + c4 * 8) = w; }
                        }
                    }
                }
                SSD_SLOAD(c + 1 < T_ / 128 ? c + 1 : c); SSD_FLOAD(c + 1 < T_ / 128 ? c + 1 : c);
            } else {
                const int nt = wave - 4, lt = nt;
                {
                const float cd = dts[384];
#pragma unroll
                for (int i = 0; i < 16; ++i) st[i] *= cd;
#pragma unroll
                for (int ks = 0; ks < 8; ++ks) {
                    const bf16x8 bfv = *(const LAS bf16x8*)(img + 8192 + off_b(ql, 2 * ks + hh));
                    st = __builtin_amdgcn_mfma_f32_32x32x16_bf16(__builtin_bit_cast(bf16x8, fr[ks]), bfv, st, 0, 0, 0);
                    if (ks == 3) __builtin_amdgcn_sched_barrier(0);
                }
                }
#pragma unroll
                for (int s2 = 0; s2 < 2; ++s2) { u32x4 w; w.x = cvtpk(st[8 * s2], st[8 * s2 + 1]); w.y = cvtpk(st[8 * s2 + 2], st[8 * s2 + 3]); w.z = cvtpk(st[8 * s2 + 4], st[8 * s2 + 5]); w.w = cvtpk(st[8 * s2 + 6], st[8 * s2 + 7]);
                    *(LAS u32x4*)(L + O_ST + (sc ^ 1) * ST_SET + ((wave - 4) * 2 + s2) * 1024 + lane * 16) = w; }
                SSD_FLOAD(c + 1 < T_ / 128 ? c + 1 : c);
                if (c + 1 < T_ / 128) { SSD_PREP(c + 1); SSD_XLOAD(c + 2 < T_ / 128 ? c + 2 : c + 1); }
            }
            SSD_BAR();
        }
#undef SSD_FLOAD
#undef SSD_XLOAD
#undef SSD_SLOAD
#undef SSD_PREP
        SSD_BAR();
    }
}

enum { E_STORE = 0, E_Z, E_RES, E_GATE, E_GU, E_QKV, E_FINAL, E_RESSEG };
struct GOp { const bf16_t* A; const bf16_t* Bt; int lda, N, K, epi; bf16_t* ob; bf16_t* ob2; bf16_t* ob3; int ldc; const float* SS; float* SSo; const bf16_t* xin; bf16_t* xo; const bf16_t* ple; };

__device__ __forceinline__ void run_gemm(const Frame& F, const GOp& op) {
    pg8::Gemm g{op.A, op.Bt, M_, op.N, op.K, op.lda};
    pg8::StaticOrder S; S.init(M_, op.N, (int)gridDim.x, (int)blockIdx.x);
    LAS float* tab = (LAS float*)(F.lds + RING_BYTES + 1024);
    switch (op.epi) {
    case E_STORE: { pg8::EpiStore E{op.ob, op.ldc, op.SS, tab}; pg8::gemm_phase(F.lds, F.tid, g, S, E); } break;
    case E_Z: { pg8::EpiZ E{op.ob, op.SS, (float*)(F.a.ws + WS_GN), tab}; pg8::gemm_phase(F.lds, F.tid, g, S, E); } break;
    case E_RES: { pg8::EpiRes<false, false> E{nullptr, op.xin, op.xo, op.SSo, nullptr, nullptr, nullptr}; pg8::gemm_phase(F.lds, F.tid, g, S, E); } break;
    case E_RESSEG: { pg8::EpiRes<false, false, true> E{nullptr, op.xin, op.xo, op.SSo, nullptr, (const float*)(F.a.ws + WS_GN), (LAS float*)(F.lds + RING_BYTES + 2048)}; pg8::gemm_phase(F.lds, F.tid, g, S, E); } break;
    case E_GATE: { pg8::EpiRes<true, false> E{nullptr, op.xin, op.xo, op.SSo, op.ple, nullptr, nullptr}; pg8::gemm_phase(F.lds, F.tid, g, S, E); } break;
    case E_FINAL: { pg8::EpiRes<true, true> E{F.a.out, op.xin, nullptr, nullptr, op.ple, nullptr, nullptr}; pg8::gemm_phase(F.lds, F.tid, g, S, E); } break;
    case E_GU: { pg8::EpiGU E{op.ob, op.SS, tab}; pg8::gemm_phase(F.lds, F.tid, g, S, E); } break;
    case E_QKV: { pg8::EpiQKV E{op.ob, (long)(op.ob2 - op.ob), (long)(op.ob3 - op.ob), op.SS, F.a.in[I_QN], F.a.in[I_KN], tab}; pg8::gemm_phase(F.lds, F.tid, g, S, E); } break;
    default: break;
    }
}

constexpr int NPHASE = 20;
__device__ __forceinline__ bool phase_gemm(const Frame& F, int ph, int i, GOp& g0) {
    unsigned char* ws = F.a.ws;
    bf16_t* XB = (bf16_t*)(ws + WS_XB); bf16_t* BIG = (bf16_t*)(ws + WS_BIG); bf16_t* AUX = (bf16_t*)(ws + WS_AUX); bf16_t* PB = (bf16_t*)(ws + WS_PB);
    float* SS = (float*)(ws + WS_SS);
    bf16_t* X2 = (bf16_t*)F.a.out;
    GOp z{}; g0 = z;
    auto W = [&](size_t off) { return (const bf16_t*)(ws + off); };
    if (i == 1) {
        if (ph != 8 && ph != 17) return false;
        g0.A = (ph == 8) ? PB : PB + (size_t)M_ * PLED; g0.lda = 256; g0.Bt = W(ph == 8 ? W_PP0 : W_PP1); g0.N = 1024; g0.K = 256; g0.epi = E_STORE; g0.ob = AUX; g0.ldc = 1024; g0.SS = nullptr; return true;
    }
    switch (ph) {
    case 1: g0.A = XB; g0.lda = 1024; g0.Bt = W(W_XBC); g0.N = 3072; g0.K = 1024; g0.epi = E_STORE; g0.ob = BIG; g0.ldc = XBC; g0.SS = SS; return true;
    case 4: g0.A = XB; g0.lda = 1024; g0.Bt = W(W_Z); g0.N = 2048; g0.K = 1024; g0.epi = E_Z; g0.ob = BIG; g0.SS = SS; return true;
    case 6: g0.A = BIG; g0.lda = XBC; g0.Bt = W(W_OUT); g0.N = 1024; g0.K = 2048; g0.epi = E_RESSEG; g0.xin = XB; g0.xo = XB; g0.SSo = SS; return true;
    case 7: g0.A = XB; g0.lda = 1024; g0.Bt = W(W_GU0); g0.N = 5632; g0.K = 1024; g0.epi = E_GU; g0.ob = BIG; g0.SS = SS; return true;
    case 8: g0.A = BIG; g0.lda = FF; g0.Bt = W(W_D0); g0.N = 1024; g0.K = FF; g0.epi = E_RES; g0.xin = XB; g0.xo = XB; g0.SSo = nullptr; return true;
    case 9: g0.A = XB; g0.lda = 1024; g0.Bt = W(W_PG0); g0.N = 1024; g0.K = 1024; g0.epi = E_GATE; g0.xin = XB; g0.xo = X2; g0.SSo = SS; g0.ple = AUX; return true;
    case 10: case 11: case 13: { const int g = (ph <= 11) ? 12 - ph : 0;   const QKVSet qs = qkv_set(ws, F.a.out, ph == 11 ? 1 : 0);
            g0.A = X2; g0.lda = 1024; g0.Bt = W(W_QKV) + (size_t)g * QG * 1024; g0.N = QG; g0.K = 1024; g0.epi = E_QKV; g0.ob = qs.q; g0.ob2 = qs.k; g0.ob3 = qs.v; g0.SS = SS; return true; }
    case 16: g0.A = AUX; g0.lda = 1024; g0.Bt = W(W_O); g0.N = 1024; g0.K = 1024; g0.epi = E_RES; g0.xin = X2; g0.xo = XB; g0.SSo = SS; return true;
    case 17: g0.A = XB; g0.lda = 1024; g0.Bt = W(W_GU1); g0.N = 5632; g0.K = 1024; g0.epi = E_GU; g0.ob = BIG; g0.SS = SS; return true;
    case 18: g0.A = BIG; g0.lda = FF; g0.Bt = W(W_D1); g0.N = 1024; g0.K = FF; g0.epi = E_RES; g0.xin = XB; g0.xo = XB; g0.SSo = nullptr; return true;
    case 19: g0.A = XB; g0.lda = 1024; g0.Bt = W(W_PG1); g0.N = 1024; g0.K = 1024; g0.epi = E_FINAL; g0.xin = XB; g0.ple = AUX; return true;
    default: return false;
    }
}

__global__ void __launch_bounds__(NTHREADS, 2) mk_fwd(Args args) {
    extern __shared__ __attribute__((aligned(16))) unsigned char lds_raw[];
    Frame F(args);
    F.lds = (LAS unsigned char*)lds_raw;
    F.tid = threadIdx.x; F.lane = F.tid & 63; F.wave = __builtin_amdgcn_readfirstlane(F.tid >> 6);
    for (int u = F.tid; u < (LDS_BYTES - LDSCTL_OFF) / 4; u += NTHREADS) ((LAS unsigned*)(F.lds + LDSCTL_OFF))[u] = 0u;
    __syncthreads();
    const int lo = args.ph_lo, hi = args.ph_hi;
    XcdBarrier bar; bar.bar = (unsigned*)(F.a.ws + WS_CTL) + 4096; bar.x = 0; bar.st = nullptr;
    unsigned bar_epoch = 0u;
    if (hi - lo > 1) bar = xcd_barrier_post((unsigned*)(F.a.ws + WS_CTL) + 4096, (volatile LAS unsigned*)(F.lds + MISC_OFF) + 8);

    for (int ph0 = lo; ph0 < hi + DUP_N; ++ph0) {
        int ph = ph0; if (DUP_N > 0) { if (DUP_PHASE >= NPHASE) { if (ph0 >= NPHASE) ph = 99; } else if (ph0 > DUP_PHASE + DUP_N) ph = ph0 - DUP_N; else if (ph0 > DUP_PHASE) ph = DUP_PHASE; }
        if (ph == 5 || ph == 12 || ph == 14) continue;
        { int t_ = threadIdx.x; asm volatile("" : "+v"(t_)); F.tid = t_; F.lane = t_ & 63; F.wave = __builtin_amdgcn_readfirstlane(t_ >> 6); }
        switch (ph) {
        case 0: p0_prologue(F); break;
        case 2: p2_conv_dt(F); break;
        case 3: p3_ssd_v4<XBC>(F, (bf16_t*)(F.a.ws + WS_BIG)); break;
        case 11: att_mfma2<2>(F, qkv_set(F.a.ws, F.a.out, 0)); break;
        case 13: att_mfma2<1>(F, qkv_set(F.a.ws, F.a.out, 1)); break;
        case 15: att_mfma2<0>(F, qkv_set(F.a.ws, F.a.out, 0)); break;
        default: break;
        }
        __syncthreads();
        for (int i = 0; i < 2; ++i) { GOp op; if (!phase_gemm(F, ph, i, op)) break;
            { int t_ = threadIdx.x; asm volatile("" : "+v"(t_)); F.tid = t_; F.lane = t_ & 63; F.wave = __builtin_amdgcn_readfirstlane(t_ >> 6); }
            run_gemm(F, op); }
        if (ph == 7) {
            const int fb = ((int)gridDim.x == 256) ? 128 : 0;
            cvt_flat(F, F.a.in[I_P], (bf16_t*)(F.a.ws + WS_PB), (size_t)M_ * PLED / 8, fb);
            cvt_flat(F, F.a.in[I_P] + (size_t)M_ * PLED, (bf16_t*)(F.a.ws + WS_PB + 8 * MiB), (size_t)M_ * PLED / 8, fb);
        }
        if (ph0 + 1 < hi + DUP_N) xcd_barrier(bar, bar_epoch);
    }
}

extern "C" void kernel_launch(void* const* d_in, const int* in_sizes, int n_in, void* d_out, int out_size, void* d_ws, size_t ws_size, hipStream_t stream) {
    static int grid = 0;
    if (grid == 0) {
        if (n_in != 21 || out_size != M_ * D_ || ws_size < WS_END) { fprintf(stderr, "kernel_launch: unexpected problem (n_in %d, out %d, ws %zu)\n", n_in, out_size, ws_size); grid = -1; return; }
        int dev = 0, cus = 0, per_cu = 0;
        hipGetDevice(&dev); hipDeviceGetAttribute(&cus, hipDeviceAttributeMultiprocessorCount, dev);
        hipFuncSetAttribute((const void*)mk_fwd, hipFuncAttributeMaxDynamicSharedMemorySize, LDS_BYTES);
        hipOccupancyMaxActiveBlocksPerMultiprocessor(&per_cu, (const void*)mk_fwd, NTHREADS, LDS_BYTES);
        if (per_cu < 1) { fprintf(stderr, "kernel_launch: occupancy query says %d blocks/CU\n", per_cu); per_cu = 1; }
        (void)hipGetLastError();
        grid = cus;
        if (grid > cus * per_cu) grid = cus * per_cu;
    }
    if (grid < 0) return;
    hipMemsetAsync((char*)d_ws + WS_CTL, 0, CTL_ZERO_BYTES, stream);
    Args a{};
    for (int i = 0; i < 21; ++i) a.in[i] = (const float*)d_in[i];
    a.out = (float*)d_out; a.ws = (unsigned char*)d_ws;
    a.ph_lo = 0; a.ph_hi = NPHASE;
    void* kargs[] = {&a};
    hipError_t e = hipLaunchCooperativeKernel((const void*)mk_fwd, dim3(grid), dim3(NTHREADS), kargs, LDS_BYTES, stream);
    if (e != hipSuccess) fprintf(stderr, "cooperative launch failed: %s (grid %d)\n", hipGetErrorString(e), grid);
}
```

Before: 1.568 ms.

## Spread weight conversion across phases, reuse rstd tables, and tune attention/SSD scheduling

Weight f32-to-bf16 conversion moves out of the prologue and is spread just-in-time across later phases, so it overlaps with other work instead of sitting in front of everything. Epilogues skip refilling the row-rstd table when the row block is unchanged. The dt projection now reads the precomputed bf16 activations and stored sums of squares instead of re-reading f32 x and splitting it into hi/lo parts, which drops one MFMA term. Also added: nontemporal loads, MFMA priority hints, an XCD-local attention work split with a peeled tile loop, a simpler barrier counter, and a different phase assignment for the second PLE conversion and GEMM. The risks are phase-ordering hazards for the relocated weight conversions and slightly lower dt precision.

```diff
diff --git a/kernel.hip b/kernel.hip
--- a/kernel.hip
+++ b/kernel.hip
@@ -134,7 +134,7 @@
 #define PG8_WAIT_L(n) asm volatile("s_waitcnt lgkmcnt(" #n ")" ::: "memory")
 #define PG8_BAR __builtin_amdgcn_s_barrier()
 #define PG8_SCHED __builtin_amdgcn_sched_barrier(0)
-    Unit cur, nxt; int ui = 0;
+    Unit cur, nxt; int ui = 0; int tabpm = -1;
     if (!S.next(0, cur)) return;
     f32x4 acc[2][2][4][2];
 #pragma unroll
@@ -201,7 +201,7 @@
         }
         if constexpr (ALIGN_EPI) { if (wr == 0) PG8_BAR; }
         if constexpr (Epi::SEG) { PG8_SCHED; E.seg_scale(acc, 3, ui, wr, fr); PG8_SCHED; }
-        E(acc, cur, wr, wc, fr, fq);
+        E(acc, cur, tabpm, wr, wc, fr, fq);
         if (!has_next) break;
 #pragma unroll
         for (int a = 0; a < 2; ++a)
@@ -242,8 +242,8 @@
 struct EpiStore {
     static constexpr bool PERM = true, SEG = false;
     bf16_t* O; int ldc; const float* SS; LAS float* tab;
-    __device__ __forceinline__ void operator()(const Acc& acc, const Unit& u, int wr, int wc, int fr, int fq) const {
-        if (SS) rs_fill(SS, u.pm, tab, wr, wc, fr, fq);
+    __device__ __forceinline__ void operator()(const Acc& acc, const Unit& u, int& tabpm, int wr, int wc, int fr, int fq) const {
+        if (SS && tabpm != u.pm) { rs_fill(SS, u.pm, tab, wr, wc, fr, fq); tabpm = u.pm; }
 #pragma unroll
         for (int ai = 0; ai < 2; ++ai)
 #pragma unroll
@@ -264,8 +264,8 @@
 struct EpiZ {
     static constexpr bool PERM = true, SEG = false;
     bf16_t* Y; const float* SS; float* GN; LAS float* tab;
-    __device__ __forceinline__ void operator()(const Acc& acc, const Unit& u, int wr, int wc, int fr, int fq) const {
-        rs_fill(SS, u.pm, tab, wr, wc, fr, fq);
+    __device__ __forceinline__ void operator()(const Acc& acc, const Unit& u, int& tabpm, int wr, int wc, int fr, int fq) const {
+        if (tabpm != u.pm) { rs_fill(SS, u.pm, tab, wr, wc, fr, fq); tabpm = u.pm; }
 #pragma unroll
         for (int ai = 0; ai < 2; ++ai)
 #pragma unroll
@@ -316,7 +316,7 @@
 #pragma unroll
                     for (int n = 0; n < 2; ++n) acc[ai][bj][m][n] *= f; }
     }
-    __device__ __forceinline__ void operator()(const Acc& acc, const Unit& u, int wr, int wc, int fr, int fq) const {
+    __device__ __forceinline__ void operator()(const Acc& acc, const Unit& u, int& tabpm, int wr, int wc, int fr, int fq) const {
 #pragma unroll
         for (int ai = 0; ai < 2; ++ai)
 #pragma unroll
@@ -348,8 +348,8 @@
 struct EpiGU {
     static constexpr bool PERM = true, SEG = false;
     bf16_t* H; const float* SS; LAS float* tab;
-    __device__ __forceinline__ void operator()(const Acc& acc, const Unit& u, int wr, int wc, int fr, int fq) const {
-        rs_fill(SS, u.pm, tab, wr, wc, fr, fq);
+    __device__ __forceinline__ void operator()(const Acc& acc, const Unit& u, int& tabpm, int wr, int wc, int fr, int fq) const {
+        if (tabpm != u.pm) { rs_fill(SS, u.pm, tab, wr, wc, fr, fq); tabpm = u.pm; }
 #pragma unroll
         for (int ai = 0; ai < 2; ++ai)
 #pragma unroll
@@ -372,10 +372,11 @@
 struct EpiQKV {
     static constexpr bool PERM = true, SEG = false;
     bf16_t* Oq; long dk, dv; const float* SS; const float* qg; const float* kg; LAS float* tab;
-    __device__ __forceinline__ void operator()(const Acc& acc, const Unit& u, int wr, int wc, int fr, int fq) const {
+    __device__ __forceinline__ void operator()(const Acc& acc, const Unit& u, int& tabpm, int wr, int wc, int fr, int fq) const {
         const int tid = (wr * 4 + wc) * 64 + fq * 16 + fr;
         f32x4 s0, s1, s2, s3;
-        if (tid < 256) { const f32x4* p = (const f32x4*)(SS + (size_t)(u.pm * BM + tid) * 16); s0 = p[0]; s1 = p[1]; s2 = p[2]; s3 = p[3]; }
+        const bool fill = (tabpm != u.pm); tabpm = u.pm;
+        if (fill && tid < 256) { const f32x4* p = (const f32x4*)(SS + (size_t)(u.pm * BM + tid) * 16); s0 = p[0]; s1 = p[1]; s2 = p[2]; s3 = p[3]; }
         const int type = u.pn >> 2;
         bf16_t* O = Oq + ((type == 1) ? dk : (type == 2) ? dv : 0l);
         f32x4 gn[2][2];
@@ -395,11 +396,13 @@
 #pragma unroll
             for (int i = 0; i < 8; ++i) f[i] += __shfl_xor(f[i], 32);
         }
+        if (fill) {
         if (tid < 256) { const float s = ((s0.x + s0.y) + (s0.z + s0.w)) + ((s1.x + s1.y) + (s1.z + s1.w)) + ((s2.x + s2.y) + (s2.z + s2.w)) + ((s3.x + s3.y) + (s3.z + s3.w));
             tab[tid] = rsqrtf(s * (1.f / 1024.f) + EPS); }
         asm volatile("s_waitcnt lgkmcnt(0)" ::: "memory");
         __builtin_amdgcn_s_barrier();
         asm volatile("" ::: "memory");
+        }
 #pragma unroll
         for (int i = 0; i < 8; ++i) { const float rs = tab[(i >> 2) * HALF + wr * 64 + (i & 3) * 16 + fr];
             if (type < 2) { float rr = rs * rsqrtf(rs * rs * f[i] * (1.f / 64.f) + EPS); if (type == 0) rr *= QSCALE; f[i] = rr; } else f[i] = rs; }
@@ -466,10 +469,9 @@
         if ((old + 1u) % nloc == 0u) {
             __builtin_amdgcn_fence(__ATOMIC_RELEASE, "agent");
             asm volatile("s_waitcnt vmcnt(0)" ::: "memory");
-            const unsigned og = xb_add(&bar[XB_TOP], 1u);
-            if ((og + 1u) % nx == 0u) xb_add(&bar[XB_TOPGEN], 1u);
-        }
-        XB_SPIN(xb_ld(&bar[XB_TOPGEN]) <= epoch, bar);
+            (void)xb_add(&bar[XB_TOP], 1u);
+        }
+        XB_SPIN(xb_ld(&bar[XB_TOP]) < nx * (epoch + 1u), bar);
         __builtin_amdgcn_fence(__ATOMIC_ACQUIRE, "agent");
         asm volatile("s_waitcnt vmcnt(0)" ::: "memory");
     }
@@ -521,7 +523,7 @@
     else { const int g = slot0 / QG, r = slot0 % QG, tile = r >> 8, t = r & 255, bj = t >> 7, wc = (t & 127) >> 5; col0 = g * QG + tile * 256 + 64 * wc + 32 * bj; }
     float tv[32];
 #pragma unroll
-    for (int i = 0; i < 32; ++i) { const int kk = 2 * i + (lane >> 5); tv[i] = src[(size_t)(k0 + kk) * w.ld + col0 + (lane & 31)]; }
+    for (int i = 0; i < 32; ++i) { const int kk = 2 * i + (lane >> 5); tv[i] = __builtin_nontemporal_load(&src[(size_t)(k0 + kk) * w.ld + col0 + (lane & 31)]); }
     if (w.gain) {
 #pragma unroll
         for (int i = 0; i < 32; ++i) tv[i] *= w.gain[k0 + 2 * i + (lane >> 5)];
@@ -539,17 +541,46 @@
 __device__ __forceinline__ void cvt_flat(const Frame& F, const float* src, bf16_t* dst, size_t n8, int first_bid = 0) {
     if ((int)blockIdx.x < first_bid) return;
     for (size_t i = (size_t)((int)blockIdx.x - first_bid) * NTHREADS + F.tid; i < n8; i += (size_t)((int)gridDim.x - first_bid) * NTHREADS) {
-        const f32x4 a = *(const f32x4*)(src + i * 8), b = *(const f32x4*)(src + i * 8 + 4);
+        const f32x4 a = __builtin_nontemporal_load((const f32x4*)(src + i * 8)), b = __builtin_nontemporal_load((const f32x4*)(src + i * 8 + 4));
         u32x4 w; w.x = cvtpk(a[0], a[1]); w.y = cvtpk(a[2], a[3]); w.z = cvtpk(b[0], b[1]); w.w = cvtpk(b[2], b[3]);
         *(u32x4*)(dst + i * 8) = w;
+    }
+}
+__device__ __forceinline__ void cvt_range(const Frame& F, int mi, int lo, int hi, int first_bid) {
+    if ((int)blockIdx.x < first_bid) return;
+    LAS float* scr = (LAS float*)(F.lds + F.wave * 16384);
+    const WDesc w = wdesc(F, mi);
+    const int gw = ((int)blockIdx.x - first_bid) * NWAVES + F.wave, NGW = ((int)gridDim.x - first_bid) * NWAVES;
+    for (int it = lo + gw; it < hi; it += NGW) cvt_item(w, it, scr, F.lane);
+}
+__device__ __forceinline__ void jit_weights(const Frame& F, int ph, bool early) {
+    const int fb = ((int)gridDim.x == 256) ? 128 : 0;
+    if (early) {
+        switch (ph) {
+        case 4: cvt_range(F, 2, 0, 32 * 32, 0); break;
+        case 6: cvt_range(F, 3, 0, 176 * 16, 0); break;
+        case 9: cvt_range(F, 7, 2 * 96 * 16, 3 * 96 * 16, 0); break;
+        case 15: cvt_range(F, 8, 0, 32 * 16, 0); break;
+        case 16: cvt_range(F, 4, 0, 176 * 16, 0); break;
+        default: break;
+        }
+        return;
+    }
+    switch (ph) {
+    case 3: cvt_range(F, 1, 0, 64 * 16, 0); break;
+    case 7: cvt_range(F, 5, 0, 32 * 44, fb); cvt_range(F, 11, 0, 32 * 4, fb); cvt_range(F, 9, 0, 32 * 16, fb); break;
+    case 10: cvt_range(F, 7, 1 * 96 * 16, 2 * 96 * 16, 0); break;
+    case 11: cvt_range(F, 7, 0, 96 * 16, 0); break;
+    case 17: cvt_range(F, 6, 0, 32 * 44, fb); cvt_range(F, 12, 0, 32 * 4, fb); cvt_range(F, 10, 0, 32 * 16, fb); break;
+    default: break;
     }
 }
 __device__ __forceinline__ void p0_prologue(const Frame& F) {
     LAS float* scr = (LAS float*)(F.lds + F.wave * 16384);
     const int gw = (int)blockIdx.x * NWAVES + F.wave, NGW = (int)gridDim.x * NWAVES;
     int base = 0;
-    for (int mi = 0; mi < NWMAT; ++mi) {
-        const WDesc w = wdesc(F, mi);
+    {
+        const WDesc w = wdesc(F, 0);
         const int nit = (w.nslots / 32) * (w.K / 64);
         int first = (gw - (base % NGW) + NGW) % NGW;
         for (int it = first; it < nit; it += NGW) cvt_item(w, it, scr, F.lane);
@@ -560,7 +591,7 @@
         const f32x4* xr = (const f32x4*)(x + (size_t)row * D_) + F.lane;
         f32x4 v[4]; float s = 0.f;
 #pragma unroll
-        for (int j = 0; j < 4; ++j) { v[j] = xr[64 * j]; s += (v[j].x * v[j].x + v[j].y * v[j].y) + (v[j].z * v[j].z + v[j].w * v[j].w); }
+        for (int j = 0; j < 4; ++j) { v[j] = __builtin_nontemporal_load(&xr[64 * j]); s += (v[j].x * v[j].x + v[j].y * v[j].y) + (v[j].z * v[j].z + v[j].w * v[j].w); }
         s = wave_sum(s);
         u32x2* o8 = (u32x2*)(XB + (size_t)row * D_) + F.lane;
 #pragma unroll
@@ -634,42 +665,31 @@
         __syncthreads();
     }
     __syncthreads();
-    const float* x = F.a.in[I_X]; const bf16_t* WH = (const bf16_t*)(F.a.ws + WS_WDT); const bf16_t* WL = WH + 32 * 1024; float* DT = (float*)(F.a.ws + WS_DT);
+    const bf16_t* XBp = (const bf16_t*)(F.a.ws + WS_XB); const float* SSp = (const float*)(F.a.ws + WS_SS);
+    const bf16_t* WH = (const bf16_t*)(F.a.ws + WS_WDT); const bf16_t* WL = WH + 32 * 1024; float* DT = (float*)(F.a.ws + WS_DT);
     const int kq = F.wave & 3, isub = F.wave >> 2;
     LAS float* part = (LAS float*)F.lds;
     for (int it2 = (int)blockIdx.x; it2 < M_ / 64; it2 += (int)gridDim.x) {
         const int item = it2 * 2 + isub;
-        const float* xr = x + (size_t)(item * 32 + ql) * D_ + kq * 256 + 8 * hh;
+        const bf16_t* xr = XBp + (size_t)(item * 32 + ql) * D_ + kq * 256 + 8 * hh;
         const bf16_t* whp = WH + ql * 1024 + kq * 256 + 8 * hh; const bf16_t* wlp = WL + ql * 1024 + kq * 256 + 8 * hh;
         f32x16_ acc;
 #pragma unroll
         for (int i = 0; i < 16; ++i) acc[i] = 0.f;
-        float ssq = 0.f;
 #pragma unroll 8
         for (int ks = 0; ks < 16; ++ks) {
-            const f32x4 a0 = *(const f32x4*)(xr + 16 * ks), a1 = *(const f32x4*)(xr + 16 * ks + 4);
-            ssq += (a0[0] * a0[0] + a0[1] * a0[1]) + (a0[2] * a0[2] + a0[3] * a0[3]) + (a1[0] * a1[0] + a1[1] * a1[1]) + (a1[2] * a1[2] + a1[3] * a1[3]);
-            u32x4 ah, al;
-            ah.x = cvtpk(a0[0], a0[1]); ah.y = cvtpk(a0[2], a0[3]); ah.z = cvtpk(a1[0], a1[1]); ah.w = cvtpk(a1[2], a1[3]);
-            al.x = cvtpk(a0[0] - bflo(ah.x), a0[1] - bfhi(ah.x)); al.y = cvtpk(a0[2] - bflo(ah.y), a0[3] - bfhi(ah.y));
-            al.z = cvtpk(a1[0] - bflo(ah.z), a1[1] - bfhi(ah.z)); al.w = cvtpk(a1[2] - bflo(ah.w), a1[3] - bfhi(ah.w));
+            const bf16x8 ah = *(const bf16x8*)(xr + 16 * ks);
             const bf16x8 bh = *(const bf16x8*)(whp + 16 * ks), bl = *(const bf16x8*)(wlp + 16 * ks);
-            acc = __builtin_amdgcn_mfma_f32_32x32x16_bf16(__builtin_bit_cast(bf16x8, ah), bh, acc, 0, 0, 0);
-            acc = __builtin_amdgcn_mfma_f32_32x32x16_bf16(__builtin_bit_cast(bf16x8, ah), bl, acc, 0, 0, 0);
-            acc = __builtin_amdgcn_mfma_f32_32x32x16_bf16(__builtin_bit_cast(bf16x8, al), bh, acc, 0, 0, 0);
+            acc = __builtin_amdgcn_mfma_f32_32x32x16_bf16(ah, bh, acc, 0, 0, 0);
+            acc = __builtin_amdgcn_mfma_f32_32x32x16_bf16(ah, bl, acc, 0, 0, 0);
         }
         LAS float* mine = part + ((isub * 4 + kq) * 17) * 64 + F.lane;
 #pragma unroll
         for (int i = 0; i < 16; ++i) mine[i * 64] = acc[i];
-        mine[16 * 64] = ssq;
         __syncthreads();
         if (kq == 0) {
             const LAS float* p0 = part + (isub * 4 * 17) * 64 + F.lane;
-            float ss = 0.f;
-#pragma unroll
-            for (int q = 0; q < 4; ++q) ss += p0[(q * 17 + 16) * 64];
-            ss += __shfl_xor(ss, 32);
-            const float rstd = rsqrtf(ss * (1.f / 1024.f) + EPS), bias = F.a.in[I_DTB][ql];
+            const float rstd = rstd_ss(SSp, item * 32 + ql), bias = F.a.in[I_DTB][ql];
 #pragma unroll
             for (int r = 0; r < 16; ++r) { const int rr = (r & 3) + 8 * (r >> 2) + 4 * hh;
                 const float a = (p0[r * 64] + p0[(17 + r) * 64]) + (p0[(34 + r) * 64] + p0[(51 + r) * 64]);
@@ -689,8 +709,10 @@
     f32x16 sa;
 #pragma unroll
     for (int i = 0; i < 16; ++i) sa[i] = b0;
+    __builtin_amdgcn_s_setprio(1);
 #pragma unroll
     for (int s = 0; s < 4; ++s) sa = __builtin_amdgcn_mfma_f32_32x32x16_bf16(kf[s], qf[s], sa, 0, 0, 0);
+    __builtin_amdgcn_s_setprio(0);
 #pragma unroll
     for (int i = 0; i < 16; ++i) sa[i] = fmaf(slope2, (float)((i & 3) + 8 * (i >> 2)), sa[i]);
     if (ti <= 0 || ti >= 4) {
@@ -722,8 +744,12 @@
     LAS float* Os = (LAS float*)(Vs + 6144); LAS float* wtab = (LAS float*)(Vs + 6144 + 32 * 272);
     const int gw = (int)blockIdx.x * NWAVES + F.wave, NGW = (int)gridDim.x * NWAVES;
     const int trb = (4 * hh + ((lane & 15) >> 2)) * VP + (16 * ((lane >> 4) & 1) + 4 * (lane & 3)) * 2;
-    for (int item = gw; item < nitems; item += NGW) {
-        const int ut = item % ntile; int rest = item / ntile; const int r = rest % d; rest /= d; const int h = rest & 15, b = rest >> 4;
+    const bool xloc = ((int)gridDim.x == 256);
+    const int lw = ((int)blockIdx.x >> 3) * NWAVES + F.wave, xq = (int)blockIdx.x & 7;
+    for (int item = xloc ? lw : gw; item < (xloc ? 512 : nitems); item += (xloc ? 256 : NGW)) {
+        int ut, r, h, b;
+        if (xloc) { constexpr int nth = ntile / 2; const int utl = item % nth; int rest = item / nth; r = rest % d; h = rest / d; ut = (xq & 1) * nth + utl; b = xq >> 1; }
+        else { ut = item % ntile; int rest = item / ntile; r = rest % d; rest /= d; h = rest & 15; b = rest >> 4; }
         const int u0 = ut * 64;
         const size_t rowqA = (size_t)b * T_ + (size_t)(u0 + ql) * d + r, rowqB = rowqA + (size_t)32 * d;
         bf16x8 qA[4], qB[4];
@@ -740,19 +766,42 @@
 #define ATT_TILE2(KF, VV, TI) do { const int i_ = (TI); u32x4 pwA[2], pwB[2]; \
             att_scores(KF, qA, i_, ql, hh, slope2, mxA, lsA, oA0, oA1, pwA); att_scores(KF, qB, i_ - 1, ql, hh, slope2, mxB, lsB, oB0, oB1, pwB); \
             _Pragma("unroll") for (int j = 0; j < 4; ++j) *(LAS u32x4*)(Vs + (8 * j + (lane >> 3)) * VP + (lane & 7) * 16) = VV[j]; \
+            __builtin_amdgcn_s_setprio(1); \
             _Pragma("unroll") for (int dt = 0; dt < 2; ++dt) _Pragma("unroll") for (int s = 0; s < 2; ++s) { \
                 const s16x4 lo = __builtin_bit_cast(s16x4, __builtin_amdgcn_ds_read_tr16_b64_v4i16((LAS v4i16_t*)(Vs + trb + (16 * s) * VP + dt * 64))); \
                 const s16x4 hi = __builtin_bit_cast(s16x4, __builtin_amdgcn_ds_read_tr16_b64_v4i16((LAS v4i16_t*)(Vs + trb + (16 * s + 8) * VP + dt * 64))); \
                 const bf16x8 vf = __builtin_shufflevector(lo, hi, 0, 1, 2, 3, 4, 5, 6, 7); \
                 { if (dt == 0) oA0 = __builtin_amdgcn_mfma_f32_32x32x16_bf16(vf, __builtin_bit_cast(bf16x8, pwA[s]), oA0, 0, 0, 0); else oA1 = __builtin_amdgcn_mfma_f32_32x32x16_bf16(vf, __builtin_bit_cast(bf16x8, pwA[s]), oA1, 0, 0, 0); } \
-                { if (dt == 0) oB0 = __builtin_amdgcn_mfma_f32_32x32x16_bf16(vf, __builtin_bit_cast(bf16x8, pwB[s]), oB0, 0, 0, 0); else oB1 = __builtin_amdgcn_mfma_f32_32x32x16_bf16(vf, __builtin_bit_cast(bf16x8, pwB[s]), oB1, 0, 0, 0); } } } while (0)
+                { if (dt == 0) oB0 = __builtin_amdgcn_mfma_f32_32x32x16_bf16(vf, __builtin_bit_cast(bf16x8, pwB[s]), oB0, 0, 0, 0); else oB1 = __builtin_amdgcn_mfma_f32_32x32x16_bf16(vf, __builtin_bit_cast(bf16x8, pwB[s]), oB1, 0, 0, 0); } } \
+            __builtin_amdgcn_s_setprio(0); } while (0)
+#define ATT_TILE2X(KF, VV, TI, DOA, DOB) do { u32x4 pwA[2], pwB[2]; \
+            if (DOA) att_scores(KF, qA, (TI), ql, hh, slope2, mxA, lsA, oA0, oA1, pwA); if (DOB) att_scores(KF, qB, (TI) - 1, ql, hh, slope2, mxB, lsB, oB0, oB1, pwB); \
+            _Pragma("unroll") for (int j = 0; j < 4; ++j) *(LAS u32x4*)(Vs + (8 * j + (lane >> 3)) * VP + (lane & 7) * 16) = VV[j]; \
+            __builtin_amdgcn_s_setprio(1); \
+            _Pragma("unroll") for (int dt = 0; dt < 2; ++dt) _Pragma("unroll") for (int s = 0; s < 2; ++s) { \
+                const s16x4 lo = __builtin_bit_cast(s16x4, __builtin_amdgcn_ds_read_tr16_b64_v4i16((LAS v4i16_t*)(Vs + trb + (16 * s) * VP + dt * 64))); \
+                const s16x4 hi = __builtin_bit_cast(s16x4, __builtin_amdgcn_ds_read_tr16_b64_v4i16((LAS v4i16_t*)(Vs + trb + (16 * s + 8) * VP + dt * 64))); \
+                const bf16x8 vf = __builtin_shufflevector(lo, hi, 0, 1, 2, 3, 4, 5, 6, 7); \
+                if (DOA) { if (dt == 0) oA0 = __builtin_amdgcn_mfma_f32_32x32x16_bf16(vf, __builtin_bit_cast(bf16x8, pwA[s]), oA0, 0, 0, 0); else oA1 = __builtin_amdgcn_mfma_f32_32x32x16_bf16(vf, __builtin_bit_cast(bf16x8, pwA[s]), oA1, 0, 0, 0); } \
+                if (DOB) { if (dt == 0) oB0 = __builtin_amdgcn_mfma_f32_32x32x16_bf16(vf, __builtin_bit_cast(bf16x8, pwB[s]), oB0, 0, 0, 0); else oB1 = __builtin_amdgcn_mfma_f32_32x32x16_bf16(vf, __builtin_bit_cast(bf16x8, pwB[s]), oB1, 0, 0, 0); } } \
+            __builtin_amdgcn_s_setprio(0); } while (0)
         const int i0 = (ut >= 2) ? 0 : 4 - 2 * ut;
         bf16x8 k0[4]; u32x4 v0[4];
+        if (i0 == 0) {
+            ATT_LOAD(0, k0, v0); ATT_TILE2X(k0, v0, 0, true, false); __builtin_amdgcn_sched_barrier(0);
+            ATT_LOAD(1, k0, v0); ATT_TILE2X(k0, v0, 1, true, true); __builtin_amdgcn_sched_barrier(0);
+            ATT_LOAD(2, k0, v0); ATT_TILE2X(k0, v0, 2, true, true); __builtin_amdgcn_sched_barrier(0);
+            ATT_LOAD(3, k0, v0); ATT_TILE2X(k0, v0, 3, true, true); __builtin_amdgcn_sched_barrier(0);
+            ATT_LOAD(4, k0, v0); ATT_TILE2X(k0, v0, 4, true, true); __builtin_amdgcn_sched_barrier(0);
+            ATT_LOAD(5, k0, v0); ATT_TILE2X(k0, v0, 5, false, true);
+        } else {
 #pragma unroll 1
-        for (int i = i0; i < 6; ++i) {
-            ATT_LOAD(i, k0, v0);
-            ATT_TILE2(k0, v0, i);
-        }
+            for (int i = i0; i < 6; ++i) {
+                ATT_LOAD(i, k0, v0);
+                ATT_TILE2(k0, v0, i);
+            }
+        }
+#undef ATT_TILE2X
 #undef ATT_LOAD
 #undef ATT_TILE2
 #define ATT_EPI(O0, O1, MX, LS, ROWQ, UQ) do { \
@@ -874,12 +923,14 @@
 #pragma unroll
                     for (int i = 0; i < 16; ++i) y[i] = 0.f;
                     if (!(wave == 1 && pass == 0)) {
+                        __builtin_amdgcn_s_setprio(1);
 #pragma unroll
                         for (int kg = 0; kg < 8; ++kg) {
                             const bf16x8 bfv = *(const LAS bf16x8*)(L + O_ST + sc * ST_SET + kg * 1024 + lane * 16);
                             y = __builtin_amdgcn_mfma_f32_32x32x16_bf16(__builtin_bit_cast(bf16x8, fr[kg]), bfv, y, 0, 0, 0);
                             if (kg == 3) __builtin_amdgcn_sched_barrier(0);
                         }
+                        __builtin_amdgcn_s_setprio(0);
 #pragma unroll
                         for (int c4 = 0; c4 < 4; ++c4) { const f32x4 e = *(const LAS f32x4*)(ea + 32 * lt + 8 * c4 + 4 * hh);
                             const u32x2 xv = *(const LAS u32x2*)(img + 16384 + off_b(ql, 4 * lt + c4) + 8 * hh);
@@ -939,12 +990,14 @@
                 const float cd = dts[384];
 #pragma unroll
                 for (int i = 0; i < 16; ++i) st[i] *= cd;
+                __builtin_amdgcn_s_setprio(1);
 #pragma unroll
                 for (int ks = 0; ks < 8; ++ks) {
                     const bf16x8 bfv = *(const LAS bf16x8*)(img + 8192 + off_b(ql, 2 * ks + hh));
                     st = __builtin_amdgcn_mfma_f32_32x32x16_bf16(__builtin_bit_cast(bf16x8, fr[ks]), bfv, st, 0, 0, 0);
                     if (ks == 3) __builtin_amdgcn_sched_barrier(0);
                 }
+                __builtin_amdgcn_s_setprio(0);
                 }
 #pragma unroll
                 for (int s2 = 0; s2 < 2; ++s2) { u32x4 w; w.x = cvtpk(st[8 * s2], st[8 * s2 + 1]); w.y = cvtpk(st[8 * s2 + 2], st[8 * s2 + 3]); w.z = cvtpk(st[8 * s2 + 4], st[8 * s2 + 5]); w.w = cvtpk(st[8 * s2 + 6], st[8 * s2 + 7]);
@@ -991,7 +1044,7 @@
     GOp z{}; g0 = z;
     auto W = [&](size_t off) { return (const bf16_t*)(ws + off); };
     if (i == 1) {
-        if (ph != 8 && ph != 17) return false;
+        if (ph != 8 && ph != 18) return false;
         g0.A = (ph == 8) ? PB : PB + (size_t)M_ * PLED; g0.lda = 256; g0.Bt = W(ph == 8 ? W_PP0 : W_PP1); g0.N = 1024; g0.K = 256; g0.epi = E_STORE; g0.ob = AUX; g0.ldc = 1024; g0.SS = nullptr; return true;
     }
     switch (ph) {
@@ -1027,6 +1080,7 @@
         int ph = ph0; if (DUP_N > 0) { if (DUP_PHASE >= NPHASE) { if (ph0 >= NPHASE) ph = 99; } else if (ph0 > DUP_PHASE + DUP_N) ph = ph0 - DUP_N; else if (ph0 > DUP_PHASE) ph = DUP_PHASE; }
         if (ph == 5 || ph == 12 || ph == 14) continue;
         { int t_ = threadIdx.x; asm volatile("" : "+v"(t_)); F.tid = t_; F.lane = t_ & 63; F.wave = __builtin_amdgcn_readfirstlane(t_ >> 6); }
+        if (ph >= 4 && ph <= 16) { jit_weights(F, ph, true); __syncthreads(); }
         switch (ph) {
         case 0: p0_prologue(F); break;
         case 2: p2_conv_dt(F); break;
@@ -1040,10 +1094,14 @@
         for (int i = 0; i < 2; ++i) { GOp op; if (!phase_gemm(F, ph, i, op)) break;
             { int t_ = threadIdx.x; asm volatile("" : "+v"(t_)); F.tid = t_; F.lane = t_ & 63; F.wave = __builtin_amdgcn_readfirstlane(t_ >> 6); }
             run_gemm(F, op); }
-        if (ph == 7) {
-            const int fb = ((int)gridDim.x == 256) ? 128 : 0;
-            cvt_flat(F, F.a.in[I_P], (bf16_t*)(F.a.ws + WS_PB), (size_t)M_ * PLED / 8, fb);
-            cvt_flat(F, F.a.in[I_P] + (size_t)M_ * PLED, (bf16_t*)(F.a.ws + WS_PB + 8 * MiB), (size_t)M_ * PLED / 8, fb);
+        if (ph == 7 || ph == 17) {
+            const int fb = ((int)gridDim.x == 256) ? 128 : 0; const size_t po = (ph == 7) ? 0 : (size_t)M_ * PLED;
+            cvt_flat(F, F.a.in[I_P] + po, (bf16_t*)(F.a.ws + WS_PB) + po, (size_t)M_ * PLED / 8, fb);
+        }
+        if (ph >= 3 && ph <= 18) {
+            __syncthreads();
+            { int t_ = threadIdx.x; asm volatile("" : "+v"(t_)); F.tid = t_; F.lane = t_ & 63; F.wave = __builtin_amdgcn_readfirstlane(t_ >> 6); }
+            jit_weights(F, ph, false);
         }
         if (ph0 + 1 < hi + DUP_N) xcd_barrier(bar, bar_epoch);
     }
```

After: 1.470 ms (median of 3 runs). 1.07x faster.
